# Performance work log

Hardware: AMD Instinct MI355X
Metric: run time of the kernel (lower is better)

Reference implementation:

```python
"""Hybrid chunk-causal streaming-encoder layer with parallel head groups.

Each layer: pre-RMSNorm -> ONE combined input projection whose columns are
partitioned between two head groups -> group A: sparse attention over keys
chosen by a lightweight token indexer (DSA style) ; group B: multi-head latent
attention with low-rank compressed KV and a decoupled rotary key (DeepSeek-V3
style) -> each group output multiplied by its own SiLU gate path (Mamba-style
widening) -> concatenation over head groups -> ONE output projection ->
residual add.

Inputs : x (BATCH, SEQ, D_MODEL) float32 plus per-layer stacked parameters.
Output : (BATCH, SEQ, D_MODEL) float32.
All mixing is chunk-causal with CHUNK = 64: query t may read key s iff
s < (t // CHUNK + 1) * CHUNK.
"""
import jax, jax.numpy as jnp
from jax import lax
import numpy as np

D_MODEL = 1024
BATCH = 16
SEQ = 2048
DEPTH = 1

CHUNK = 64
ROPE_THETA = 10000.0
RMS_EPS = 1e-6
NEG_INF = -1e30

A_HEADS = 8
A_HEAD_DIM = 64
A_WIDTH = A_HEADS * A_HEAD_DIM
IDX_HEADS = 8
IDX_DIM = 64
IDX_ROPE_DIM = 32
TOPK_MAX = 256
SPARSE_Q_BLOCK = 32

B_HEADS = 8
B_NOPE_DIM = 64
B_ROPE_DIM = 32
B_QK_DIM = B_NOPE_DIM + B_ROPE_DIM
B_V_DIM = 64
B_WIDTH = B_HEADS * B_V_DIM
Q_LORA = 384
KV_LORA = 256
DENSE_Q_BLOCK = 128

D_MIX = A_WIDTH + B_WIDTH
IN_SPLITS = (A_WIDTH, A_WIDTH, A_WIDTH, A_WIDTH, IDX_HEADS * IDX_DIM, IDX_DIM, IDX_HEADS,
             Q_LORA, KV_LORA, B_ROPE_DIM, B_WIDTH)
D_IN = 4 * A_WIDTH + IDX_HEADS * IDX_DIM + IDX_DIM + IDX_HEADS + Q_LORA + KV_LORA + B_ROPE_DIM + B_WIDTH


def rms_norm(x, g):
    xf = x.astype(jnp.float32)
    y = xf * lax.rsqrt(jnp.mean(xf * xf, axis=-1, keepdims=True) + RMS_EPS)
    return (y * g.astype(jnp.float32)).astype(x.dtype)


def rope(x, pos):
    d = x.shape[-1]
    half = d // 2
    freqs = jnp.power(ROPE_THETA, -jnp.arange(half, dtype=jnp.float32) * 2.0 / d)
    ang = pos.astype(jnp.float32)[:, None] * freqs[None, :]
    cos = jnp.cos(ang)[None, :, None, :]
    sin = jnp.sin(ang)[None, :, None, :]
    xf = x.astype(jnp.float32)
    x1, x2 = xf[..., :half], xf[..., half:]
    return jnp.concatenate([x1 * cos - x2 * sin, x2 * cos + x1 * sin], axis=-1).astype(x.dtype)


def chunk_limit(pos):
    return (pos // CHUNK + 1) * CHUNK


def indexer_sparse_attention(q, k, v, q_idx, k_idx, w_idx, pos):
    """q,k,v (B,S,H,dh); q_idx (B,S,Hi,Di); k_idx (B,S,Di); w_idx (B,S,Hi).
    Indexer I[t,s] = sum_h w[t,h] relu(q_idx[t,h].k_idx[s]); each query keeps the
    top-k admissible keys and attends over the gathered keys/values."""
    B, S, H, dh = q.shape
    topk = min(TOPK_MAX, S // 4)
    nblk = S // SPARSE_Q_BLOCK
    key_pos = jnp.arange(S, dtype=jnp.int32)
    idx_scale = (IDX_DIM * IDX_HEADS) ** -0.5
    att_scale = dh ** -0.5

    def to_blocks(a):
        return jnp.moveaxis(a.reshape(B, nblk, SPARSE_Q_BLOCK, *a.shape[2:]), 1, 0)

    def block(args):
        qb, qib, wb, pb = args
        limit = chunk_limit(pb)
        rel = jax.nn.relu(jnp.einsum('bqhd,bsd->bqhs', qib, k_idx).astype(jnp.float32))
        score = jnp.einsum('bqhs,bqh->bqs', rel, wb.astype(jnp.float32)) * idx_scale
        admissible = key_pos[None, :] < limit[:, None]
        score = jnp.where(admissible[None], score, NEG_INF)
        _, sel = lax.top_k(score, topk)
        valid = sel < limit[None, :, None]
        k_sel = jax.vmap(lambda kb, ib: kb[ib])(k, sel)
        v_sel = jax.vmap(lambda vb, ib: vb[ib])(v, sel)
        logits = jnp.einsum('bqhd,bqkhd->bhqk', qb, k_sel).astype(jnp.float32) * att_scale
        logits = jnp.where(valid[:, None], logits, NEG_INF)
        p = jax.nn.softmax(logits, axis=-1).astype(v.dtype)
        return jnp.einsum('bhqk,bqkhd->bqhd', p, v_sel)

    out = lax.map(block, (to_blocks(q), to_blocks(q_idx), to_blocks(w_idx),
                          pos.reshape(nblk, SPARSE_Q_BLOCK)))
    return jnp.moveaxis(out, 0, 1).reshape(B, S, H, dh)


def chunk_causal_attention(q, k, v, pos):
    """q,k (B,S,H,dq); v (B,S,H,dv); block-causal chunk mask, 128-query blocks."""
    B, S, H, dq = q.shape
    dv = v.shape[-1]
    nblk = S // DENSE_Q_BLOCK
    scale = dq ** -0.5

    def block(args):
        qb, pb = args
        logits = jnp.einsum('bqhd,bshd->bhqs', qb, k).astype(jnp.float32) * scale
        mask = pos[None, :] < chunk_limit(pb)[:, None]
        logits = jnp.where(mask[None, None], logits, NEG_INF)
        p = jax.nn.softmax(logits, axis=-1).astype(v.dtype)
        return jnp.einsum('bhqs,bshd->bqhd', p, v)

    qbl = jnp.moveaxis(q.reshape(B, nblk, DENSE_Q_BLOCK, H, dq), 1, 0)
    out = lax.map(block, (qbl, pos.reshape(nblk, DENSE_Q_BLOCK)))
    return jnp.moveaxis(out, 0, 1).reshape(B, S, H, dv)


def setup_inputs(seed: int = 0) -> dict:
    key = jax.random.key(seed)
    ks = jax.random.split(key, 12)
    f32 = jnp.float32

    def gain(k, n):
        return 1.0 + 0.02 * jax.random.normal(k, (DEPTH, n), f32)

    x = jax.random.normal(ks[0], (BATCH, SEQ, D_MODEL), f32)
    norm_gain = gain(ks[1], D_MODEL)
    w_in = jax.random.normal(ks[2], (DEPTH, D_MODEL, D_IN), f32) * D_MODEL ** -0.5
    a_q_norm = gain(ks[3], A_HEAD_DIM)
    a_k_norm = gain(ks[4], A_HEAD_DIM)
    b_q_latent_norm = gain(ks[5], Q_LORA)
    b_kv_latent_norm = gain(ks[6], KV_LORA)
    w_uq = jax.random.normal(ks[7], (DEPTH, Q_LORA, B_HEADS * B_QK_DIM), f32) * Q_LORA ** -0.5
    w_ukv = jax.random.normal(ks[8], (DEPTH, KV_LORA, B_HEADS * (B_NOPE_DIM + B_V_DIM)), f32) * KV_LORA ** -0.5
    b_q_norm = gain(ks[9], B_QK_DIM)
    b_k_norm = gain(ks[10], B_QK_DIM)
    w_out = jax.random.normal(ks[11], (DEPTH, D_MIX, D_MODEL), f32) * D_MIX ** -0.5
    return {"x": x, "norm_gain": norm_gain, "w_in": w_in, "a_q_norm": a_q_norm,
            "a_k_norm": a_k_norm, "b_q_latent_norm": b_q_latent_norm,
            "b_kv_latent_norm": b_kv_latent_norm, "w_uq": w_uq, "w_ukv": w_ukv,
            "b_q_norm": b_q_norm, "b_k_norm": b_k_norm, "w_out": w_out}


def reference(x, norm_gain, w_in, a_q_norm, a_k_norm, b_q_latent_norm, b_kv_latent_norm,
              w_uq, w_ukv, b_q_norm, b_k_norm, w_out):
    B, S, _ = x.shape
    pos = jnp.arange(S, dtype=jnp.int32)
    offsets = [int(o) for o in np.cumsum(IN_SPLITS)[:-1]]
    h = x
    for l in range(DEPTH):
        xn = rms_norm(h, norm_gain[l])
        proj = xn @ w_in[l]
        (q_a, k_a, v_a, g_a, q_i, k_i, w_i,
         c_q, c_kv, k_rope, g_b) = jnp.split(proj, offsets, axis=-1)

        q_a = rope(rms_norm(q_a.reshape(B, S, A_HEADS, A_HEAD_DIM), a_q_norm[l]), pos)
        k_a = rope(rms_norm(k_a.reshape(B, S, A_HEADS, A_HEAD_DIM), a_k_norm[l]), pos)
        v_a = v_a.reshape(B, S, A_HEADS, A_HEAD_DIM)
        q_i = q_i.reshape(B, S, IDX_HEADS, IDX_DIM)
        q_i = jnp.concatenate([rope(q_i[..., :IDX_ROPE_DIM], pos), q_i[..., IDX_ROPE_DIM:]], axis=-1)
        k_i = k_i[:, :, None, :]
        k_i = jnp.concatenate([rope(k_i[..., :IDX_ROPE_DIM], pos), k_i[..., IDX_ROPE_DIM:]], axis=-1)[:, :, 0, :]
        o_a = indexer_sparse_attention(q_a, k_a, v_a, q_i, k_i, w_i, pos)

        q_b = (rms_norm(c_q, b_q_latent_norm[l]) @ w_uq[l]).reshape(B, S, B_HEADS, B_QK_DIM)
        kv = (rms_norm(c_kv, b_kv_latent_norm[l]) @ w_ukv[l]).reshape(B, S, B_HEADS, B_NOPE_DIM + B_V_DIM)
        k_nope, v_b = kv[..., :B_NOPE_DIM], kv[..., B_NOPE_DIM:]
        k_rope_h = jnp.broadcast_to(k_rope[:, :, None, :], (B, S, B_HEADS, B_ROPE_DIM))
        k_b = jnp.concatenate([k_nope, k_rope_h], axis=-1)
        q_b = rms_norm(q_b, b_q_norm[l])
        k_b = rms_norm(k_b, b_k_norm[l])
        q_b = jnp.concatenate([q_b[..., :B_NOPE_DIM], rope(q_b[..., B_NOPE_DIM:], pos)], axis=-1)
        k_b = jnp.concatenate([k_b[..., :B_NOPE_DIM], rope(k_b[..., B_NOPE_DIM:], pos)], axis=-1)
        o_b = chunk_causal_attention(q_b, k_b, v_b, pos)

        mixed = jnp.concatenate([o_a.reshape(B, S, A_WIDTH) * jax.nn.silu(g_a),
                                 o_b.reshape(B, S, B_WIDTH) * jax.nn.silu(g_b)], axis=-1)
        h = h + mixed @ w_out[l]
    return h
```

## Files before the change

kernel.hip:

```cpp
#include <hip/hip_runtime.h>
#include <cstdint>
#include <cstdio>

constexpr int BATCH = 16, SEQ = 2048, DMODEL = 1024, MTOK = BATCH * SEQ;
constexpr int NP = 3840;
constexpr int C_QA = 0, C_KA = 512, C_VA = 1024, C_GA = 1536, C_QI = 2048, C_GB = 2560, C_CQ = 3072, C_CKV = 3456, C_KI = 3712, C_KR = 3776, C_WI = 3808;
constexpr int D_IN_OLD = 3816;
constexpr float RMS_EPS = 1e-6f;
constexpr float LOG2E = 1.4426950408889634f;
constexpr float C2A = 0.125f * LOG2E;
constexpr float C2B = 0.10206207261596575f * LOG2E;

constexpr size_t MiB = 1u << 20;
constexpr size_t WS_CTL = 0;
constexpr size_t WS_WIN = 2 * MiB;
constexpr size_t WS_WUQ = 10 * MiB;
constexpr size_t WS_WUKV = 11 * MiB;
constexpr size_t WS_WOUT = 12 * MiB;
constexpr size_t WS_ROPE = 14 * MiB;
constexpr size_t WS_XN = 16 * MiB;
constexpr size_t WS_MIXED = WS_XN;
constexpr size_t WS_PROJ = 80 * MiB;
constexpr size_t WS_QB = 320 * MiB;
constexpr size_t WS_KVR = 368 * MiB;
constexpr size_t WS_KB = 432 * MiB;
constexpr size_t WS_MASK = 480 * MiB;
constexpr size_t WS_END = 488 * MiB;

typedef unsigned short bf16;
typedef short bf16x8_t __attribute__((ext_vector_type(8)));
typedef short s16x4_t __attribute__((ext_vector_type(4)));
typedef float f32x16_t __attribute__((ext_vector_type(16)));
typedef float f32x4_t __attribute__((ext_vector_type(4)));
typedef unsigned u32x4_t __attribute__((ext_vector_type(4)));
typedef unsigned u32x2_t __attribute__((ext_vector_type(2)));
#define LAS __attribute__((address_space(3)))

__device__ __forceinline__ unsigned f2bf(float f) { unsigned u = __builtin_bit_cast(unsigned, f); return (u + 0x7fffu + ((u >> 16) & 1u)) >> 16; }
__device__ __forceinline__ unsigned pk2(float lo, float hi) { return f2bf(lo) | (f2bf(hi) << 16); }
__device__ __forceinline__ float bflo(unsigned u) { return __builtin_bit_cast(float, u << 16); }
__device__ __forceinline__ float bfhi(unsigned u) { return __builtin_bit_cast(float, u & 0xffff0000u); }
__device__ __forceinline__ float bf2f(bf16 b) { return __builtin_bit_cast(float, (unsigned)b << 16); }
__device__ __forceinline__ int crow(int r, int hi) { return (r & 3) + 8 * (r >> 2) + 4 * hi; }

__device__ __forceinline__ int opaque_tid() { int t = (int)threadIdx.x; asm volatile("" : "+v"(t)); return t; }

namespace pg8 {
#define PG8_LAS __attribute__((address_space(3)))
typedef unsigned short bf16_t;
typedef short bf16x8 __attribute__((ext_vector_type(8)));
typedef float f32x4 __attribute__((ext_vector_type(4)));
typedef unsigned u32x4 __attribute__((ext_vector_type(4)));
constexpr int BM = 256, BK = 64, HALF = 128, HTB = HALF * BK * 2  , STAGE_BYTES = 8 * HTB, NXCD = 8, WGM = 8;

__host__ __device__ __forceinline__ int lds_byte(int r, int c) { const int st = (r >> 4) * 2 + (c >> 5), rr = r & 15, cc = c & 31, ob = rr * 64 + cc * 2; return st * 1024 + (ob ^ (((ob >> 9) & 1) << 5)); }
__host__ __device__ __forceinline__ void stage_rc(int b, int& R, int& C) { const int st = b / 1024, sb = b % 1024, swz = sb ^ (((sb >> 9) & 1) << 5); R = (st >> 1) * 16 + swz / 64; C = (st & 1) * 32 + (swz % 64) / 2; }
__host__ __device__ __forceinline__ int perm32(int rho) { const int n = rho >> 4, i = rho & 15; return 8 * (i >> 2) + 4 * n + (i & 3); }

struct Unit { int pm, pn; };
struct Gemm { const bf16_t* A; const bf16_t* Bt; int M, N, K, lda; };

struct StaticOrder {
    int nM, nN, nwg, G, c;
    __host__ __device__ void init(int M, int N, int G_, int c_) { nM = M / BM; nN = N / BM; nwg = nM * nN; G = G_; c = c_; }
    __host__ __device__ bool next(int i, Unit& u) const {
        const long L = (long)i * G + c; if (L >= nwg) return false;
        int wgid = (int)L; { const int q = nwg / NXCD, r = nwg % NXCD, xcd = wgid % NXCD, off = wgid / NXCD; wgid = (xcd < r ? xcd * (q + 1) : r * (q + 1) + (xcd - r) * q) + off; }
        const int nig = WGM * nN, gid = wgid / nig, fm = gid * WGM, gsz = (nM - fm) < WGM ? (nM - fm) : WGM;
        u.pm = fm + ((wgid % nig) % gsz); u.pn = (wgid % nig) / gsz; return true;
    }
    __device__ __forceinline__ void a_ready(const Unit&) const {}
    __device__ __forceinline__ void done(const Unit&) const {}
};

__device__ __forceinline__ unsigned cvt_pk_bf16(float lo, float hi) { unsigned r; asm volatile("v_cvt_pk_bf16_f32 %0, %1, %2" : "=v"(r) : "v"(lo), "v"(hi)); return r; }
typedef float f32x2 __attribute__((ext_vector_type(2)));
__device__ __forceinline__ f32x2 gelu_pk(f32x2 v) {
    const f32x2 av = __builtin_elementwise_abs(v), d = av * 0.2316418882f + 1.0f;
    f32x2 t; t.x = __builtin_amdgcn_rcpf(d.x); t.y = __builtin_amdgcn_rcpf(d.y);
    f32x2 q = t * 0.5307027145f + (-0.7265760135f); q = q * t + 0.7107068705f; q = q * t + (-0.142248368f); q = q * t + 0.127414796f; q = q * t;
    const f32x2 s = (v * v) * (-0.72134752044f);
    f32x2 e; e.x = __builtin_amdgcn_exp2f(s.x); e.y = __builtin_amdgcn_exp2f(s.y);
    const f32x2 m = v * (q * e), r = v - m;
    f32x2 o; o.x = v.x < 0.f ? m.x : r.x; o.y = v.y < 0.f ? m.y : r.y; return o;
}

template <int ACT  > struct EpiBf16 {
    static constexpr bool PERM = true, AFTER_DRAIN = false; static_assert(ACT == 0 || ACT == 1, "EpiBf16: ACT is 0 (none) or 1 (gelu_pk)");
    bf16_t* O; int ldc; const float* bias; int split_cols; size_t split_stride; float scale0;
    __device__ __forceinline__ void operator()(const f32x4 (&acc)[2][2][4][2], const Unit& u, int wr, int wc, int fr, int fq) const {
        const int row0 = u.pm * BM + wr * 64 + fr; int colt = u.pn * BM; bf16_t* base = O;
        float sc = 1.f; if (split_cols) { const int t = colt / split_cols; base += (size_t)t * split_stride; colt -= t * split_cols; if (t == 0) sc = scale0; }
        const int col0 = colt + wc * 32 + 8 * fq, bcol0 = u.pn * BM + wc * 32 + 8 * fq;
        f32x4 bv[2][2];
#pragma unroll
        for (int bj = 0; bj < 2; ++bj)
#pragma unroll
            for (int n = 0; n < 2; ++n) bv[bj][n] = bias ? *(const f32x4*)(bias + bcol0 + bj * HALF + 4 * n) : (f32x4){0.f, 0.f, 0.f, 0.f};
#pragma unroll
        for (int ai = 0; ai < 2; ++ai)
#pragma unroll
            for (int m = 0; m < 4; ++m) { bf16_t* rowp = base + (size_t)(row0 + ai * HALF + m * 16) * ldc + col0;
#pragma unroll
                for (int bj = 0; bj < 2; ++bj) { f32x4 v0 = acc[ai][bj][m][0] + bv[bj][0], v1 = acc[ai][bj][m][1] + bv[bj][1];
                    if (ACT == 1) { f32x2 a = gelu_pk((f32x2){v0[0], v0[1]}), b = gelu_pk((f32x2){v0[2], v0[3]}), c = gelu_pk((f32x2){v1[0], v1[1]}), d = gelu_pk((f32x2){v1[2], v1[3]});
                        v0 = (f32x4){a.x, a.y, b.x, b.y}; v1 = (f32x4){c.x, c.y, d.x, d.y}; }
                    v0 = v0 * sc; v1 = v1 * sc; u32x4 w; w.x = cvt_pk_bf16(v0[0], v0[1]); w.y = cvt_pk_bf16(v0[2], v0[3]); w.z = cvt_pk_bf16(v1[0], v1[1]); w.w = cvt_pk_bf16(v1[2], v1[3]);
                    *(u32x4*)(rowp + bj * HALF) = w; } }
    }
};
template <class Epi, class Sched, bool ALIGN_EPI = false, bool SP2 = false>
__device__ __forceinline__ void gemm_phase(PG8_LAS unsigned char* lds, const Gemm g, const Sched& S, const Epi& E) {
    const int tid = opaque_tid(), wid = __builtin_amdgcn_readfirstlane(tid >> 6), lane = tid & 63, wr = wid >> 2, wc = wid & 3, fr = lane & 15, fq = lane >> 4;
    const int K = g.K, nt = K / BK, lda = g.lda;
    unsigned voffA[2], voffB[2];
#pragma unroll
    for (int i = 0; i < 2; ++i) { int R, C; stage_rc(tid * 16 + i * 8192, R, C); const int Rb = Epi::PERM ? ((R & ~31) + perm32(R & 31)) : R;
        voffA[i] = (unsigned)(R * lda + C) * 2u; voffB[i] = (unsigned)(Rb * K + C) * 2u; }
    const size_t kstep = (size_t)(BK * 2);
    const size_t hstepA = (size_t)HALF * lda * 2, hstepB = (size_t)HALF * K * 2;
    const size_t tstepA = 2 * hstepA, tstepB = 2 * hstepB;
    const unsigned ldsw = (unsigned)wid * 1024u;
    const int aoff = lds_byte(wr * 64 + fr, fq * 8), boff = lds_byte(wc * 32 + fr, fq * 8);
#define PG8_SA(b, h) (((b) * 2 + (h)) * HTB)
#define PG8_SB(b, h) ((4 + (b) * 2 + (h)) * HTB)
#define PG8_STAGE(bufoff, gbase, voff) do { _Pragma("unroll") for (int _i = 0; _i < 2; ++_i) \
        __builtin_amdgcn_global_load_lds((const unsigned*)((const char*)(gbase) + (voff)[_i]), (PG8_LAS unsigned*)(lds + (bufoff) + ldsw + _i * 8192), 16, 0, 0); } while (0)
#define PG8_LDA(dst, b, h) do { _Pragma("unroll") for (int m = 0; m < 4; ++m) _Pragma("unroll") for (int k = 0; k < 2; ++k) dst[m][k] = *(const PG8_LAS bf16x8*)(lds + PG8_SA(b, h) + aoff + m * 2048 + k * 1024); } while (0)
#define PG8_LDB(dst, b, h) do { _Pragma("unroll") for (int n = 0; n < 2; ++n) _Pragma("unroll") for (int k = 0; k < 2; ++k) dst[n][k] = *(const PG8_LAS bf16x8*)(lds + PG8_SB(b, h) + boff + n * 2048 + k * 1024); } while (0)
#define PG8_MMA(ai, bj, At, Bt) do { __builtin_amdgcn_s_setprio(1); _Pragma("unroll") for (int m = 0; m < 4; ++m) _Pragma("unroll") for (int n = 0; n < 2; ++n) _Pragma("unroll") for (int k = 0; k < 2; ++k) \
        acc[ai][bj][m][n] = __builtin_amdgcn_mfma_f32_16x16x32_bf16(Bt[n][k], At[m][k], acc[ai][bj][m][n], 0, 0, 0); __builtin_amdgcn_s_setprio(0); } while (0)
#define PG8_WAIT_V(n) asm volatile("s_waitcnt vmcnt(" #n ")" ::: "memory")
#define PG8_WAIT_L(n) asm volatile("s_waitcnt lgkmcnt(" #n ")" ::: "memory")
#define PG8_BAR __builtin_amdgcn_s_barrier()
#define PG8_SCHED __builtin_amdgcn_sched_barrier(0)
    Unit cur, nxt; int ui = 0;
    if (!S.next(0, cur)) return;
    f32x4 acc[2][2][4][2];
#pragma unroll
    for (int a = 0; a < 2; ++a)
#pragma unroll
        for (int b = 0; b < 2; ++b)
#pragma unroll
            for (int m = 0; m < 4; ++m)
#pragma unroll
                for (int n = 0; n < 2; ++n) acc[a][b][m][n] = (f32x4){0.f, 0.f, 0.f, 0.f};
    bf16x8 At[4][2], B0[2][2], B1[2][2];
    const char* cA = (const char*)g.A + (size_t)cur.pm * tstepA; const char* cB = (const char*)g.Bt + (size_t)cur.pn * tstepB;
    S.a_ready(cur);
    if constexpr (SP2) {
        PG8_STAGE(PG8_SB(0, 0), cB, voffB); PG8_STAGE(PG8_SB(0, 1), cB + hstepB, voffB); PG8_STAGE(PG8_SA(0, 0), cA, voffA); PG8_STAGE(PG8_SA(0, 1), cA + hstepA, voffA);
        if (wr == 1) PG8_BAR;
        PG8_WAIT_V(2); PG8_BAR;
        PG8_STAGE(PG8_SB(1, 0), cB + kstep, voffB); PG8_STAGE(PG8_SA(1, 0), cA + kstep, voffA); PG8_STAGE(PG8_SB(1, 1), cB + hstepB + kstep, voffB);
        PG8_WAIT_V(6); PG8_BAR;
    } else {
        PG8_STAGE(PG8_SB(0, 0), cB, voffB); PG8_STAGE(PG8_SA(0, 0), cA, voffA); PG8_STAGE(PG8_SB(0, 1), cB + hstepB, voffB); PG8_STAGE(PG8_SA(0, 1), cA + hstepA, voffA);
        if (wr == 1) PG8_BAR;
        PG8_WAIT_V(4); PG8_BAR;
        PG8_STAGE(PG8_SB(1, 0), cB + kstep, voffB); PG8_STAGE(PG8_SA(1, 0), cA + kstep, voffA); PG8_STAGE(PG8_SB(1, 1), cB + hstepB + kstep, voffB);
        PG8_WAIT_V(6); PG8_BAR;
    }
    for (;;) {
        const bool has_next = S.next(ui + 1, nxt);
        const char* nA = has_next ? (const char*)g.A + (size_t)nxt.pm * tstepA : cA; const char* nB = has_next ? (const char*)g.Bt + (size_t)nxt.pn * tstepB : cB;
        for (int t = 0; t < nt; t += 2) {
            const bool last = (t == nt - 2);
            const char* a1 = cA + (size_t)(t + 1) * kstep;
            const char* a2 = last ? nA : cA + (size_t)(t + 2) * kstep; const char* b2 = last ? nB : cB + (size_t)(t + 2) * kstep;
            const char* a3 = a2 + kstep; const char* b3 = b2 + kstep;
            if (last && has_next) S.a_ready(nxt);
            if constexpr (SP2) {
            PG8_LDB(B0, 0, 0); PG8_LDB(B1, 0, 1); PG8_SCHED; PG8_LDA(At, 0, 0); PG8_STAGE(PG8_SA(1, 1), a1 + hstepA, voffA);
            PG8_WAIT_V(8); PG8_WAIT_L(0); PG8_BAR; PG8_MMA(0, 0, At, B0); PG8_MMA(0, 1, At, B1); PG8_BAR; PG8_SCHED;
            PG8_LDA(At, 0, 1); PG8_STAGE(PG8_SB(0, 0), b2, voffB); PG8_STAGE(PG8_SB(0, 1), b2 + hstepB, voffB); PG8_STAGE(PG8_SA(0, 0), a2, voffA);
            PG8_WAIT_V(8); PG8_WAIT_L(0); PG8_BAR; PG8_MMA(1, 0, At, B0); PG8_MMA(1, 1, At, B1); PG8_BAR; PG8_SCHED;
            PG8_LDB(B0, 1, 0); PG8_LDB(B1, 1, 1); PG8_SCHED; PG8_LDA(At, 1, 0); PG8_STAGE(PG8_SA(0, 1), a2 + hstepA, voffA);
            PG8_WAIT_V(8); PG8_WAIT_L(0); PG8_BAR; PG8_MMA(0, 0, At, B0); PG8_MMA(0, 1, At, B1); PG8_BAR; PG8_SCHED;
            PG8_LDA(At, 1, 1); PG8_STAGE(PG8_SB(1, 0), b3, voffB); PG8_STAGE(PG8_SB(1, 1), b3 + hstepB, voffB); PG8_STAGE(PG8_SA(1, 0), a3, voffA);
            PG8_WAIT_V(8); PG8_WAIT_L(0); PG8_BAR; PG8_MMA(1, 0, At, B0); PG8_MMA(1, 1, At, B1); PG8_BAR; PG8_SCHED;
            } else {
            PG8_LDB(B0, 0, 0); PG8_SCHED; PG8_LDA(At, 0, 0); PG8_STAGE(PG8_SA(1, 1), a1 + hstepA, voffA);
            PG8_WAIT_L(8); PG8_BAR; PG8_WAIT_L(0); PG8_MMA(0, 0, At, B0); PG8_BAR; PG8_SCHED;
            PG8_LDB(B1, 0, 1); PG8_STAGE(PG8_SB(0, 0), b2, voffB);
            PG8_BAR; PG8_WAIT_L(0); PG8_MMA(0, 1, At, B1); PG8_BAR;
            PG8_LDA(At, 0, 1); PG8_STAGE(PG8_SA(0, 0), a2, voffA);
            PG8_BAR; PG8_WAIT_L(0); PG8_MMA(1, 0, At, B0); PG8_BAR; PG8_SCHED;
            PG8_STAGE(PG8_SB(0, 1), b2 + hstepB, voffB);
            PG8_WAIT_V(6); PG8_BAR; PG8_MMA(1, 1, At, B1); PG8_BAR;
            PG8_LDB(B0, 1, 0); PG8_SCHED; PG8_LDA(At, 1, 0); PG8_STAGE(PG8_SA(0, 1), a2 + hstepA, voffA);
            PG8_WAIT_L(8); PG8_BAR; PG8_WAIT_L(0); PG8_MMA(0, 0, At, B0); PG8_BAR; PG8_SCHED;
            PG8_LDB(B1, 1, 1); PG8_STAGE(PG8_SB(1, 0), b3, voffB);
            PG8_BAR; PG8_WAIT_L(0); PG8_MMA(0, 1, At, B1); PG8_BAR;
            PG8_LDA(At, 1, 1); PG8_STAGE(PG8_SA(1, 0), a3, voffA);
            PG8_BAR; PG8_WAIT_L(0); PG8_MMA(1, 0, At, B0); PG8_BAR; PG8_SCHED;
            PG8_STAGE(PG8_SB(1, 1), b3 + hstepB, voffB);
            PG8_WAIT_V(6); PG8_BAR; PG8_MMA(1, 1, At, B1); PG8_BAR;
            }
        }
        if constexpr (ALIGN_EPI) { if (wr == 0) PG8_BAR; }
        if constexpr (!Epi::AFTER_DRAIN) { E(acc, cur, wr, wc, fr, fq); S.done(cur); }
        if (!has_next) break;
#pragma unroll
        for (int a = 0; a < 2; ++a)
#pragma unroll
            for (int b = 0; b < 2; ++b)
#pragma unroll
                for (int m = 0; m < 4; ++m)
#pragma unroll
                    for (int n = 0; n < 2; ++n) acc[a][b][m][n] = (f32x4){0.f, 0.f, 0.f, 0.f};
        cur = nxt; cA = nA; cB = nB; ++ui;
        if constexpr (ALIGN_EPI) { if (wr == 1) PG8_BAR; }
    }
    PG8_WAIT_V(0);
    if constexpr (!ALIGN_EPI) { if (wr == 0) PG8_BAR; }
    PG8_BAR;
    if constexpr (Epi::AFTER_DRAIN) { E.fused(acc, cur, wr, wc, fr, fq, lds, wid, lane); S.done(cur); }
#undef PG8_SA
#undef PG8_SB
#undef PG8_STAGE
#undef PG8_LDA
#undef PG8_LDB
#undef PG8_MMA
#undef PG8_WAIT_V
#undef PG8_WAIT_L
#undef PG8_BAR
#undef PG8_SCHED
}
}

#ifndef PG8_SP2
#define PG8_SP2 true
#endif
#ifndef PG8_ALIGN
#define PG8_ALIGN true
#endif

namespace pg8 {
struct EpiResF32 {
    static constexpr bool PERM = false, AFTER_DRAIN = false;
    const float* base; float* out; int ldc;
    __device__ __forceinline__ void operator()(const f32x4 (&acc)[2][2][4][2], const Unit& u, int wr, int wc, int fr, int fq) const {
        const int col0 = u.pn * BM + wc * 32 + 4 * fq;
#pragma unroll
        for (int ai = 0; ai < 2; ++ai)
#pragma unroll
            for (int m = 0; m < 4; ++m) { const size_t off = (size_t)(u.pm * BM + ai * HALF + wr * 64 + m * 16 + fr) * ldc + col0;
#pragma unroll
                for (int bj = 0; bj < 2; ++bj)
#pragma unroll
                    for (int n = 0; n < 2; ++n) { const f32x4 b = *(const f32x4*)(base + off + bj * HALF + n * 16); *(f32x4*)(out + off + bj * HALF + n * 16) = b + acc[ai][bj][m][n]; } }
    }
};
}

constexpr int GEMM_LDS = pg8::STAGE_BYTES;

__device__ __forceinline__ void rope_table_elem(float* ct, float* st, int idx) {
    const int pos = idx >> 5, j = idx & 31;
    const float freq = exp2f(-(float)j * (13.287712379549449f / 32.0f));
    const float ang = (float)pos * freq;
    double rev = (double)ang * 0.15915494309189535;
    rev -= floor(rev);
    const float fr = (float)rev;
    ct[idx] = __builtin_amdgcn_cosf(fr);
    st[idx] = __builtin_amdgcn_sinf(fr);
}

__device__ __forceinline__ int win_src_col(int n) {
    if (n < 2560) return n;
    if (n < 3072) return n - 2560 + 3304;
    if (n < 3456) return n - 3072 + 2632;
    if (n < 3712) return n - 3456 + 3016;
    if (n < 3776) return n - 3712 + 2560;
    if (n < 3808) return n - 3776 + 3272;
    if (n < 3816) return n - 3808 + 2624;
    return -1;
}
__device__ __forceinline__ void wtrans_tile(LAS float* t, const float* __restrict__ W, int K, int Nold, bf16* __restrict__ WT, int n0, int k0, bool remap, int tid) {
    __syncthreads();
    for (int i = tid; i < 4096; i += 512) { const int kk = i >> 6, nn = i & 63; const int n = n0 + nn; const int src = remap ? win_src_col(n) : n;
        t[kk * 65 + nn] = (src >= 0) ? W[(size_t)(k0 + kk) * Nold + src] : 0.f; }
    __syncthreads();
    for (int i = tid; i < 4096; i += 512) { const int nn = i >> 6, kk = i & 63; WT[(size_t)(n0 + nn) * K + k0 + kk] = (bf16)f2bf(t[kk * 65 + nn]); }
}

__device__ __forceinline__ float wave_sum(float v) {
#pragma unroll
    for (int o = 1; o < 64; o <<= 1) v += __shfl_xor(v, o);
    return v;
}
__device__ __forceinline__ void rmsnorm_x_row(const float* __restrict__ x, const float* __restrict__ g, bf16* __restrict__ xn, int row, int lane) {
    const f32x4_t* xr = (const f32x4_t*)(x + (size_t)row * DMODEL) + lane;
    const f32x4_t* gr = (const f32x4_t*)g + lane;
    f32x4_t v[4]; float s = 0.f;
#pragma unroll
    for (int j = 0; j < 4; ++j) { v[j] = xr[64 * j]; s += (v[j].x * v[j].x + v[j].y * v[j].y) + (v[j].z * v[j].z + v[j].w * v[j].w); }
    const float rs = 1.0f / sqrtf(wave_sum(s) * (1.0f / DMODEL) + RMS_EPS);
    u32x2_t* o = (u32x2_t*)(xn + (size_t)row * DMODEL) + lane;
#pragma unroll
    for (int j = 0; j < 4; ++j) { const f32x4_t gg = gr[64 * j]; u32x2_t w; w.x = pk2(v[j].x * rs * gg.x, v[j].y * rs * gg.y); w.y = pk2(v[j].z * rs * gg.z, v[j].w * rs * gg.w); o[64 * j] = w; }
}

__device__ __forceinline__ void post_a_row(bf16* __restrict__ proj, const float* __restrict__ aq_g, const float* __restrict__ ak_g,
                                           const float* __restrict__ cq_g, const float* __restrict__ ckv_g, const float* __restrict__ ropec, const float* __restrict__ ropes, int row, int lane) {
    const int pos = row & (SEQ - 1);
    bf16* p = proj + (size_t)row * NP;
    const float* cs = ropec + pos * 32; const float* sn = ropes + pos * 32;
    const int h = lane >> 3, j = lane & 7;
#pragma unroll
    for (int which = 0; which < 2; ++which) {
        bf16* base = p + (which ? C_KA : C_QA) + 64 * h;
        const float* g = which ? ak_g : aq_g;
        const u32x2_t r1 = *(const u32x2_t*)(base + 4 * j), r2 = *(const u32x2_t*)(base + 32 + 4 * j);
        float x1[4] = {bflo(r1.x), bfhi(r1.x), bflo(r1.y), bfhi(r1.y)}, x2[4] = {bflo(r2.x), bfhi(r2.x), bflo(r2.y), bfhi(r2.y)};
        float ss = 0.f;
#pragma unroll
        for (int i = 0; i < 4; ++i) ss += x1[i] * x1[i] + x2[i] * x2[i];
        ss += __shfl_xor(ss, 1); ss += __shfl_xor(ss, 2); ss += __shfl_xor(ss, 4);
        const float rs = 1.0f / sqrtf(ss * (1.0f / 64.0f) + RMS_EPS);
        const float sc = which ? 1.0f : C2A;
        float o1[4], o2[4];
#pragma unroll
        for (int i = 0; i < 4; ++i) { const int d = 4 * j + i; const float a = x1[i] * rs * g[d], b = x2[i] * rs * g[d + 32]; const float c = cs[d], s = sn[d];
            o1[i] = (a * c - b * s) * sc; o2[i] = (b * c + a * s) * sc; }
        u32x2_t w1, w2; w1.x = pk2(o1[0], o1[1]); w1.y = pk2(o1[2], o1[3]); w2.x = pk2(o2[0], o2[1]); w2.y = pk2(o2[2], o2[3]);
        *(u32x2_t*)(base + 4 * j) = w1; *(u32x2_t*)(base + 32 + 4 * j) = w2;
    }
    {
        bf16* base = p + C_QI + 64 * h;
        const unsigned r1 = *(const unsigned*)(base + 2 * j), r2 = *(const unsigned*)(base + 16 + 2 * j);
        const float a0 = bflo(r1), a1 = bfhi(r1), b0 = bflo(r2), b1 = bfhi(r2);
        const float c0 = cs[4 * j], s0 = sn[4 * j], c1 = cs[4 * j + 2], s1 = sn[4 * j + 2];
        *(unsigned*)(base + 2 * j) = pk2(a0 * c0 - b0 * s0, a1 * c1 - b1 * s1);
        *(unsigned*)(base + 16 + 2 * j) = pk2(b0 * c0 + a0 * s0, b1 * c1 + a1 * s1);
    }
    if (lane < 8) {
        bf16* base = p + C_KI;
        const unsigned r1 = *(const unsigned*)(base + 2 * j), r2 = *(const unsigned*)(base + 16 + 2 * j);
        const float a0 = bflo(r1), a1 = bfhi(r1), b0 = bflo(r2), b1 = bfhi(r2);
        const float c0 = cs[4 * j], s0 = sn[4 * j], c1 = cs[4 * j + 2], s1 = sn[4 * j + 2];
        *(unsigned*)(base + 2 * j) = pk2(a0 * c0 - b0 * s0, a1 * c1 - b1 * s1);
        *(unsigned*)(base + 16 + 2 * j) = pk2(b0 * c0 + a0 * s0, b1 * c1 + a1 * s1);
    }
    {
        unsigned* base = (unsigned*)(p + C_CQ + 6 * lane);
        const unsigned r0 = base[0], r1 = base[1], r2 = base[2];
        float v[6] = {bflo(r0), bfhi(r0), bflo(r1), bfhi(r1), bflo(r2), bfhi(r2)};
        float ss = 0.f;
#pragma unroll
        for (int i = 0; i < 6; ++i) ss += v[i] * v[i];
        const float rs = 1.0f / sqrtf(wave_sum(ss) * (1.0f / 384.0f) + RMS_EPS);
        const float* g = cq_g + 6 * lane;
        base[0] = pk2(v[0] * rs * g[0], v[1] * rs * g[1]); base[1] = pk2(v[2] * rs * g[2], v[3] * rs * g[3]); base[2] = pk2(v[4] * rs * g[4], v[5] * rs * g[5]);
    }
    {
        u32x2_t* base = (u32x2_t*)(p + C_CKV + 4 * lane);
        const u32x2_t r = *base;
        float v[4] = {bflo(r.x), bfhi(r.x), bflo(r.y), bfhi(r.y)};
        float ss = (v[0] * v[0] + v[1] * v[1]) + (v[2] * v[2] + v[3] * v[3]);
        const float rs = 1.0f / sqrtf(wave_sum(ss) * (1.0f / 256.0f) + RMS_EPS);
        const float* g = ckv_g + 4 * lane;
        u32x2_t w; w.x = pk2(v[0] * rs * g[0], v[1] * rs * g[1]); w.y = pk2(v[2] * rs * g[2], v[3] * rs * g[3]);
        *base = w;
    }
}

__device__ __forceinline__ void post_b_row(bf16* __restrict__ qb, const bf16* __restrict__ kvr, const bf16* __restrict__ proj, bf16* __restrict__ kb,
                                           const float* __restrict__ bq_g, const float* __restrict__ bk_g, const float* __restrict__ ropec, const float* __restrict__ ropes, int row, int lane) {
    const int pos = row & (SEQ - 1);
    const float* cs = ropec + pos * 32; const float* sn = ropes + pos * 32;
    const int h = lane >> 3, j = lane & 7;
    const float c0 = cs[4 * j], s0 = sn[4 * j], c1 = cs[4 * j + 2], s1 = sn[4 * j + 2];
#pragma unroll
    for (int which = 0; which < 2; ++which) {
        const bf16* nsrc = which ? (kvr + (size_t)row * 1024 + 128 * h + 8 * j) : (qb + (size_t)row * 768 + 96 * h + 8 * j);
        const bf16* rsrc = which ? (proj + (size_t)row * NP + C_KR + 2 * j) : (qb + (size_t)row * 768 + 96 * h + 64 + 2 * j);
        const float* g = which ? bk_g : bq_g;
        const u32x4_t rn = *(const u32x4_t*)nsrc;
        const unsigned r1 = *(const unsigned*)rsrc, r2 = *(const unsigned*)(rsrc + 16);
        float v[8] = {bflo(rn.x), bfhi(rn.x), bflo(rn.y), bfhi(rn.y), bflo(rn.z), bfhi(rn.z), bflo(rn.w), bfhi(rn.w)};
        const float a0 = bflo(r1), a1 = bfhi(r1), b0 = bflo(r2), b1 = bfhi(r2);
        float ss = (a0 * a0 + a1 * a1) + (b0 * b0 + b1 * b1);
#pragma unroll
        for (int i = 0; i < 8; ++i) ss += v[i] * v[i];
        ss += __shfl_xor(ss, 1); ss += __shfl_xor(ss, 2); ss += __shfl_xor(ss, 4);
        const float rs = 1.0f / sqrtf(ss * (1.0f / 96.0f) + RMS_EPS);
        const float sc = which ? 1.0f : C2B;
        u32x4_t wn;
        { const float* gn = g + 8 * j; const float q = rs * sc;
          wn.x = pk2(v[0] * q * gn[0], v[1] * q * gn[1]); wn.y = pk2(v[2] * q * gn[2], v[3] * q * gn[3]); wn.z = pk2(v[4] * q * gn[4], v[5] * q * gn[5]); wn.w = pk2(v[6] * q * gn[6], v[7] * q * gn[7]); }
        const float A0 = a0 * rs * g[64 + 2 * j], A1 = a1 * rs * g[64 + 2 * j + 1], B0 = b0 * rs * g[80 + 2 * j], B1 = b1 * rs * g[80 + 2 * j + 1];
        const unsigned w1 = pk2((A0 * c0 - B0 * s0) * sc, (A1 * c1 - B1 * s1) * sc), w2 = pk2((B0 * c0 + A0 * s0) * sc, (B1 * c1 + A1 * s1) * sc);
        bf16* dst = which ? (kb + (size_t)row * 768 + 96 * h) : (qb + (size_t)row * 768 + 96 * h);
        *(u32x4_t*)(dst + 8 * j) = wn; *(unsigned*)(dst + 64 + 2 * j) = w1; *(unsigned*)(dst + 80 + 2 * j) = w2;
    }
}

constexpr int IDX_QPITCH = 1040;
constexpr int IDX_LDS = 32 * IDX_QPITCH + 2 * 8 * 32 * 4 + 8 * 32 * 4;
constexpr int TOPK = 256;

__device__ __forceinline__ unsigned sortable_key(float x) { const unsigned u = __builtin_bit_cast(unsigned, x + 0.0f); return (u & 0x80000000u) ? ~u : (u | 0x80000000u); }

__device__ __forceinline__ void indexer_unit(LAS unsigned char* lds, const bf16* __restrict__ proj, unsigned long long* __restrict__ mask, int b, int qb) {
    const int tid = opaque_tid(), lane = tid & 63, w = __builtin_amdgcn_readfirstlane(tid >> 6), r32 = lane & 31, hi = lane >> 5;
    const int L = 64 * ((qb >> 1) + 1), nt32 = L >> 5;
    const int nloc = (nt32 - w + 7) >> 3;
    unsigned long long* mbase = mask + ((size_t)(b * 64 + qb) * 64) * 16;
    if (L <= TOPK) {
        for (int i = 0; i < nloc; ++i) { const int j = w + 8 * i; if (lane < 16) mbase[(size_t)j * 16 + lane] = ~0ull; }
        return;
    }
    const size_t row0 = (size_t)b * SEQ + 32 * qb;
    __syncthreads();
    for (int c = tid; c < 32 * 64; c += 512) { const int r = c >> 6, ch = c & 63;
        *(LAS u32x4_t*)(lds + r * IDX_QPITCH + ch * 16) = *(const u32x4_t*)(proj + (row0 + r) * NP + C_QI + ch * 8); }
    LAS float* wl = (LAS float*)(lds + 32 * IDX_QPITCH + 2048);
    if (tid < 256) { const int q = tid & 31, hh = tid >> 5; wl[hh * 32 + q] = bf2f(proj[(row0 + q) * NP + C_WI + hh]); }
    __syncthreads();
    unsigned key[8][16];
    const LAS unsigned char* qrow = lds + r32 * IDX_QPITCH + hi * 16;
#pragma unroll
    for (int i = 0; i < 8; ++i) {
        if (i < nloc) {
            const int j = w + 8 * i;
            const bf16* kp = proj + ((size_t)b * SEQ + 32 * j + r32) * NP + C_KI + 8 * hi;
            bf16x8_t kf[4];
#pragma unroll
            for (int s = 0; s < 4; ++s) kf[s] = *(const bf16x8_t*)(kp + 16 * s);
            f32x16_t tot;
#pragma unroll
            for (int r = 0; r < 16; ++r) tot[r] = 0.f;
#pragma unroll 1
            for (int h = 0; h < 8; ++h) {
                const float wh = wl[h * 32 + r32];
                f32x16_t acc;
#pragma unroll
                for (int r = 0; r < 16; ++r) acc[r] = 0.f;
#pragma unroll
                for (int s = 0; s < 4; ++s) { const bf16x8_t qf = *(const LAS bf16x8_t*)(qrow + (64 * h + 16 * s) * 2); acc = __builtin_amdgcn_mfma_f32_32x32x16_bf16(kf[s], qf, acc, 0, 0, 0); }
#pragma unroll
                for (int r = 0; r < 16; ++r) tot[r] = fmaf(wh, fmaxf(acc[r], 0.f), tot[r]);
            }
#pragma unroll
            for (int r = 0; r < 16; ++r) key[i][r] = sortable_key(tot[r]);
            __builtin_amdgcn_sched_barrier(0);
        } else {
#pragma unroll
            for (int r = 0; r < 16; ++r) key[i][r] = 0u;
        }
    }
    LAS int* cnts = (LAS int*)(lds + 32 * IDX_QPITCH);
    int step = 0;
#define IDX_REDUCE(cntvar, totvar) do { int c_ = (cntvar); c_ += __shfl_xor(c_, 32); const int buf_ = (step & 1) * 256; ++step; \
        if (lane < 32) cnts[buf_ + w * 32 + lane] = c_; __syncthreads(); int t_ = 0; _Pragma("unroll") for (int ww = 0; ww < 8; ++ww) t_ += cnts[buf_ + ww * 32 + r32]; (totvar) = t_; } while (0)
    unsigned T = 0u;
    for (int bit = 31; bit >= 0; --bit) {
        const unsigned cand = T | (1u << bit);
        int cnt = 0;
#pragma unroll
        for (int i = 0; i < 8; ++i) if (i < nloc) {
#pragma unroll
            for (int r = 0; r < 16; ++r) cnt += (key[i][r] >= cand) ? 1 : 0; }
        int tot; IDX_REDUCE(cnt, tot);
        if (tot >= TOPK) T = cand;
    }
    int cgt = 0, ceq = 0;
#pragma unroll
    for (int i = 0; i < 8; ++i) if (i < nloc) {
#pragma unroll
        for (int r = 0; r < 16; ++r) { cgt += (key[i][r] > T) ? 1 : 0; ceq += (key[i][r] == T) ? 1 : 0; } }
    int tgt, teq; IDX_REDUCE(cgt, tgt); IDX_REDUCE(ceq, teq);
    const int need = TOPK - tgt;
    int X = 1 << 20;
    if (__any(teq > need)) {
        X = 0;
        for (int bit = 10; bit >= 0; --bit) {
            const int cand = X | (1 << bit);
            int cnt = 0;
#pragma unroll
            for (int i = 0; i < 8; ++i) if (i < nloc) {
                const int ti = cand - 32 * (w + 8 * i) - 4 * hi;
#pragma unroll
                for (int r = 0; r < 16; ++r) cnt += (key[i][r] == T && ((r & 3) + 8 * (r >> 2)) < ti) ? 1 : 0; }
            int tot; IDX_REDUCE(cnt, tot);
            if (tot < need) X = cand;
        }
    }
#undef IDX_REDUCE
#pragma unroll
    for (int i = 0; i < 8; ++i) if (i < nloc) {
        const int j = w + 8 * i;
        const int xi = X - 32 * j - 4 * hi;
        unsigned long long mine = 0ull;
#pragma unroll
        for (int r = 0; r < 16; ++r) {
            const bool sel = (key[i][r] > T) || (key[i][r] == T && ((r & 3) + 8 * (r >> 2)) <= xi);
            const unsigned long long bal = __ballot(sel);
            if (lane == r) mine = bal; }
        if (lane < 16) mbase[(size_t)j * 16 + lane] = mine;
    }
}

struct AttnArgs { const bf16* Q; const bf16* K; const bf16* V; const bf16* G; bf16* O; const unsigned long long* mask; int qpitch, qhs, kpitch, khs, vpitch, vhs, gpitch, ocol; };

template <int DQK> struct AttnCfg { static constexpr int KP = (DQK + 8) * 2, VP = 192, K_OFF = 0, V_OFF = 64 * KP, WS_OFF = V_OFF + 64 * VP, LDS = WS_OFF + 8 * 64 * 4; };

template <int DQK, bool MASKED>
__device__ __forceinline__ void attn_unit8(LAS unsigned char* lds, const AttnArgs& a, int b, int h, int q0) {
    typedef AttnCfg<DQK> C;
    const int tid = opaque_tid(), lane = tid & 63, w = __builtin_amdgcn_readfirstlane(tid >> 6), r32 = lane & 31, hi = lane >> 5;
    const size_t rowb = (size_t)b * SEQ;
    const int qw = q0 + 32 * w, ntw = (qw >> 6) + 1, nt = (q0 >> 6) + 4;
    constexpr int NS = DQK / 16;
    bf16x8_t qf[NS];
    { const bf16* qp = a.Q + (rowb + qw + r32) * a.qpitch + h * a.qhs + 8 * hi;
#pragma unroll
      for (int s = 0; s < NS; ++s) qf[s] = *(const bf16x8_t*)(qp + 16 * s); }
    f32x16_t o0, o1;
#pragma unroll
    for (int r = 0; r < 16; ++r) { o0[r] = 0.f; o1[r] = 0.f; }
    float m = -INFINITY, l = 0.f;
    LAS float* wsf = (LAS float*)(lds + C::WS_OFF) + w * 64;
    const bf16* Kh = a.K + rowb * a.kpitch + h * a.khs; const bf16* Vh = a.V + rowb * a.vpitch + h * a.vhs;
    const unsigned long long* mrow = MASKED ? a.mask + ((size_t)(b * 64 + (qw >> 5)) * 64) * 16 : nullptr;
    const LAS unsigned char* kfrag = lds + C::K_OFF + r32 * C::KP + hi * 16;
    const LAS unsigned char* vfrag = lds + C::V_OFF + (4 * hi + ((lane & 15) >> 2)) * C::VP + (16 * ((lane >> 4) & 1) + 4 * (lane & 3)) * 2;
    for (int t = 0; t < nt; ++t) {
        __syncthreads();
        constexpr int KCH = DQK / 8;
        for (int c = tid; c < 64 * KCH; c += 512) { const int r = c / KCH, ch = c % KCH;
            *(LAS u32x4_t*)(lds + C::K_OFF + r * C::KP + ch * 16) = *(const u32x4_t*)(Kh + (size_t)(64 * t + r) * a.kpitch + ch * 8); }
        for (int c = tid; c < 64 * 8; c += 512) { const int r = c >> 3, ch = c & 7;
            *(LAS u32x4_t*)(lds + C::V_OFF + r * C::VP + ch * 16) = *(const u32x4_t*)(Vh + (size_t)(64 * t + r) * a.vpitch + ch * 8); }
        __syncthreads();
        if (t < ntw) {
            f32x16_t p0, p1;
#pragma unroll
            for (int r = 0; r < 16; ++r) { p0[r] = 0.f; p1[r] = 0.f; }
#pragma unroll
            for (int s = 0; s < NS; ++s) {
                const bf16x8_t k0 = *(const LAS bf16x8_t*)(kfrag + s * 32), k1 = *(const LAS bf16x8_t*)(kfrag + 32 * C::KP + s * 32);
                p0 = __builtin_amdgcn_mfma_f32_32x32x16_bf16(k0, qf[s], p0, 0, 0, 0);
                p1 = __builtin_amdgcn_mfma_f32_32x32x16_bf16(k1, qf[s], p1, 0, 0, 0);
            }
            if (MASKED) {
                const unsigned long long* mw = mrow + (size_t)(2 * t) * 16;
#pragma unroll
                for (int r = 0; r < 16; ++r) { const unsigned long long w0 = mw[r], w1 = mw[16 + r];
                    if (!((w0 >> lane) & 1ull)) p0[r] = -INFINITY;
                    if (!((w1 >> lane) & 1ull)) p1[r] = -INFINITY; }
            }
            float mx = fmaxf(p0[0], p1[0]);
#pragma unroll
            for (int r = 1; r < 16; ++r) mx = fmaxf(mx, fmaxf(p0[r], p1[r]));
            mx = fmaxf(mx, __shfl_xor(mx, 32));
            const float mnew = fmaxf(m, mx), muse = (mnew == -INFINITY) ? 0.f : mnew;
            const float alpha = __builtin_amdgcn_exp2f(m - muse);
            float rs = 0.f;
#pragma unroll
            for (int r = 0; r < 16; ++r) { p0[r] = __builtin_amdgcn_exp2f(p0[r] - muse); p1[r] = __builtin_amdgcn_exp2f(p1[r] - muse); rs += p0[r] + p1[r]; }
            rs += __shfl_xor(rs, 32);
            l = l * alpha + rs; m = mnew;
            if (hi == 0) wsf[r32] = alpha;
            asm volatile("s_waitcnt lgkmcnt(0)" ::: "memory");
#pragma unroll
            for (int r = 0; r < 16; ++r) { const float f = wsf[crow(r, hi)]; o0[r] *= f; o1[r] *= f; }
            bf16x8_t pa[4];
#pragma unroll
            for (int k = 0; k < 4; ++k) { u32x4_t pw;
#pragma unroll
                for (int i = 0; i < 4; ++i) { const float lo = (k < 2) ? p0[8 * (k & 1) + 2 * i] : p1[8 * (k & 1) + 2 * i], hh = (k < 2) ? p0[8 * (k & 1) + 2 * i + 1] : p1[8 * (k & 1) + 2 * i + 1]; pw[i] = pk2(lo, hh); }
                pa[k] = __builtin_bit_cast(bf16x8_t, pw); }
#pragma unroll
            for (int k = 0; k < 4; ++k) {
#pragma unroll
                for (int db = 0; db < 2; ++db) {
                    const LAS unsigned char* vp = vfrag + (16 * k) * C::VP + db * 64;
                    const s16x4_t lo = __builtin_bit_cast(s16x4_t, __builtin_amdgcn_ds_read_tr16_b64_v4i16((LAS s16x4_t*)vp));
                    const s16x4_t hh = __builtin_bit_cast(s16x4_t, __builtin_amdgcn_ds_read_tr16_b64_v4i16((LAS s16x4_t*)(vp + 8 * C::VP)));
                    const bf16x8_t vb = (bf16x8_t){lo[0], lo[1], lo[2], lo[3], hh[0], hh[1], hh[2], hh[3]};
                    if (db == 0) o0 = __builtin_amdgcn_mfma_f32_32x32x16_bf16(pa[k], vb, o0, 0, 0, 0);
                    else o1 = __builtin_amdgcn_mfma_f32_32x32x16_bf16(pa[k], vb, o1, 0, 0, 0);
                }
            }
        }
    }
    asm volatile("s_waitcnt lgkmcnt(0)" ::: "memory");
    if (hi == 0) wsf[32 + r32] = l;
    asm volatile("s_waitcnt lgkmcnt(0)" ::: "memory");
#pragma unroll
    for (int r = 0; r < 16; ++r) {
        const int row = qw + crow(r, hi);
        const float inv = 1.0f / wsf[32 + crow(r, hi)];
        const bf16* gp = a.G + (rowb + row) * a.gpitch + 64 * h;
        bf16* op = a.O + (rowb + row) * 1024 + a.ocol + 64 * h;
        const float g0 = bf2f(gp[r32]), g1 = bf2f(gp[32 + r32]);
        const float s0 = g0 / (1.0f + __expf(-g0)), s1 = g1 / (1.0f + __expf(-g1));
        op[r32] = (bf16)f2bf(o0[r] * inv * s0); op[32 + r32] = (bf16)f2bf(o1[r] * inv * s1);
    }
}
namespace fa {
using bf16x8=__attribute__((ext_vector_type(8)))short;
using s16x4=__attribute__((ext_vector_type(4)))short;
using f32x16=__attribute__((ext_vector_type(16)))float;
using u32x4=__attribute__((ext_vector_type(4)))unsigned;
constexpr int SEQ=2048,D=64;
constexpr int NW=8,QBLK=32,QB=QBLK*NW,KVBLK=64,NQB=SEQ/QB;
__device__ __forceinline__ int crow(int r,int hi){return (r&3)+8*(r>>2)+4*hi;}
#define SBAR() __builtin_amdgcn_sched_barrier(0)
__device__ __forceinline__ void allneg(f32x16&p0,f32x16&p1){
  const float NEG=-INFINITY;
  #pragma unroll
  for(int r=0;r<16;++r){p0[r]=NEG;p1[r]=NEG;}
}

constexpr int NSLOT=3, SLOTB=8192, SLOTKMAX=12288;
constexpr int LDS_K=0, LDS_V=NSLOT*SLOTKMAX, LDS_WS=LDS_V+NSLOT*SLOTB, LDS_OST=LDS_WS+NW*64*4, LDS_BYTES=LDS_OST+NW*4096;
__device__ __forceinline__ void glds16(const void*gsrc,unsigned lds_dst){unsigned keep;
  asm volatile("s_mov_b32 %0, m0\n\ts_mov_b32 m0, %2\n\ts_nop 0\n\tglobal_load_lds_dwordx4 %1, off\n\ts_mov_b32 m0, %0":"=&s"(keep):"v"(gsrc),"s"(lds_dst):"memory");}
__device__ __forceinline__ float max3f(float a,float b,float c){float r;asm("v_max3_f32 %0, %1, %2, %3":"=v"(r):"v"(a),"v"(b),"v"(c));return r;}
__device__ __forceinline__ float max2f(float a,float b){float r;asm("v_max_f32_e32 %0, %1, %2":"=v"(r):"v"(a),"v"(b));return r;}
__device__ __forceinline__ float fadd_s(float a,float b){float r;asm("v_add_f32_e32 %0, %1, %2":"=v"(r):"v"(a),"v"(b));return r;}
__device__ __forceinline__ float fsub_s(float a,float b){float r;asm("v_sub_f32_e32 %0, %1, %2":"=v"(r):"v"(a),"v"(b));return r;}
typedef float f32x2_t __attribute__((ext_vector_type(2))); typedef __bf16 bf16x2_t __attribute__((ext_vector_type(2)));
__device__ __forceinline__ unsigned cvtpk_s(float lo,float hi){f32x2_t v={lo,hi};bf16x2_t b=__builtin_convertvector(v,bf16x2_t);return __builtin_bit_cast(unsigned,b);}
#define WAIT_BAR(N) asm volatile("s_waitcnt vmcnt(" #N ") lgkmcnt(0)\n\ts_barrier":::"memory")

template<int NS> __device__ __forceinline__ void qkt(f32x16&p0,f32x16&p1,const char*Kslot,const bf16x8*qr,int r32,int hi){
  const char*kb=Kslot+hi*1024+r32*16;
  #pragma unroll
  for(int d0=0;d0<NS;++d0){
    const bf16x8 b0=*reinterpret_cast<const bf16x8*>(kb+d0*2048);
    const bf16x8 b1=*reinterpret_cast<const bf16x8*>(kb+d0*2048+512);
    if(d0==0){p0=__builtin_amdgcn_mfma_f32_32x32x16_bf16(b0,qr[0],f32x16{},0,0,0);p1=__builtin_amdgcn_mfma_f32_32x32x16_bf16(b1,qr[0],f32x16{},0,0,0);}
    else{p0=__builtin_amdgcn_mfma_f32_32x32x16_bf16(b0,qr[d0],p0,0,0,0);p1=__builtin_amdgcn_mfma_f32_32x32x16_bf16(b1,qr[d0],p1,0,0,0);}}
}
typedef __attribute__((address_space(3))) const char* lds_cptr;
typedef short v4i16_t __attribute__((ext_vector_type(4)));
template<int NS> __device__ __forceinline__ void kloadN(bf16x8*kf,lds_cptr kp){
  #pragma unroll
  for(int d0=0;d0<NS;++d0){ kf[2*d0]=*(const __attribute__((address_space(3))) bf16x8*)(kp+d0*2048); kf[2*d0+1]=*(const __attribute__((address_space(3))) bf16x8*)(kp+d0*2048+512); }
}
__device__ __forceinline__ void kload2(bf16x8*kf,lds_cptr kp,int j){ kf[2*j]=*(const __attribute__((address_space(3))) bf16x8*)(kp+j*2048); kf[2*j+1]=*(const __attribute__((address_space(3))) bf16x8*)(kp+j*2048+512); }
__device__ __forceinline__ s16x4 vtr(lds_cptr p){ return __builtin_bit_cast(s16x4,__builtin_amdgcn_ds_read_tr16_b64_v4i16((__attribute__((address_space(3))) v4i16_t*)p)); }
__device__ __forceinline__ float rowmax(const f32x16&p0,const f32x16&p1){
  float a=max3f(p0[0],p0[1],p1[0]),b=max3f(p0[2],p0[3],p1[1]);a=max3f(a,p1[2],p1[3]);
  #pragma unroll
  for(int r=4;r<16;r+=4){a=max3f(a,p0[r],p0[r+1]);b=max3f(b,p0[r+2],p0[r+3]);a=max3f(a,p1[r],p1[r+1]);b=max3f(b,p1[r+2],p1[r+3]);}
  const float m=max2f(a,b);
  auto rr=__builtin_amdgcn_permlane32_swap(__float_as_uint(m),__float_as_uint(m),false,false);
  return max2f(__uint_as_float(rr[0]),__uint_as_float(rr[1]));
}
__device__ __forceinline__ void pv(f32x16*o,int vb,bf16x8 pa0,bf16x8 pa1,bf16x8 pa2,bf16x8 pa3){
  #pragma unroll
  for(int d0=0;d0<2;++d0){s16x4 lo[4],hi[4];
    #pragma unroll
    for(int ks=0;ks<4;++ks){
      asm volatile("ds_read_b64_tr_b16 %0,%1 offset:%c2":"=&v"(lo[ks]):"v"(vb),"i"(d0*4096+ks*1024):"memory");
      asm volatile("ds_read_b64_tr_b16 %0,%1 offset:%c2":"=&v"(hi[ks]):"v"(vb),"i"(d0*4096+ks*1024+512):"memory");}
    asm volatile("s_waitcnt lgkmcnt(0)":::"memory");SBAR();
    #define PK(k) (bf16x8){lo[k][0],lo[k][1],lo[k][2],lo[k][3],hi[k][0],hi[k][1],hi[k][2],hi[k][3]}
    o[d0]=__builtin_amdgcn_mfma_f32_32x32x16_bf16(pa0,PK(0),o[d0],0,0,0);
    o[d0]=__builtin_amdgcn_mfma_f32_32x32x16_bf16(pa1,PK(1),o[d0],0,0,0);
    o[d0]=__builtin_amdgcn_mfma_f32_32x32x16_bf16(pa2,PK(2),o[d0],0,0,0);
    o[d0]=__builtin_amdgcn_mfma_f32_32x32x16_bf16(pa3,PK(3),o[d0],0,0,0);
    #undef PK
  }
}

#ifndef ATTN_STORE16
#define ATTN_STORE16(p,v) (*(u32x4*)(p)=(v))
#endif
template<int THRL,bool SEL,int NS> __device__ __forceinline__ void attn_unit(int b,int h,int qb,const AttnArgs&a,char*shm){
  const int tid=opaque_tid(),lane=tid&63,r32=lane&31,hi=lane>>5; const int wid=__builtin_amdgcn_readfirstlane(tid>>6);
  const long rowbase=(long)b*SEQ; const int q0=qb*QB;
  const long qpitch=a.qpitch,kpitch=a.kpitch,vpitch=a.vpitch;
  const bf16*Qw=a.Q+(rowbase+q0+wid*QBLK)*qpitch+h*a.qhs;
  const bf16*Kh=a.K+rowbase*kpitch+h*a.khs,*Vh=a.V+rowbase*vpitch+h*a.vhs;
  typedef const __attribute__((address_space(4))) unsigned long long* cmask_t;
  const cmask_t mrow=SEL?(cmask_t)(a.mask+((size_t)(b*64+(q0>>5)+wid)*64)*16):(cmask_t)nullptr;
  unsigned long long mk[32];
  const unsigned lds0=(unsigned)(uintptr_t)shm;
  float*wsf=(float*)(shm+LDS_WS)+wid*64;
  const bf16*ksrc=Kh+(long)lane*kpitch+wid*8;
  const bf16*vsrc=Vh+(long)(16*(wid&3)+(lane>>2))*vpitch+(wid>>2)*32+(lane&3)*8;
  const unsigned kdst=lds0+LDS_K+wid*1024, vdst=lds0+LDS_V+wid*1024;
  const bf16*ksrc2=Kh+(long)lane*kpitch+(8+(wid&3))*8; const unsigned kdst2=lds0+LDS_K+(8+(wid&3))*1024;
  #define KS(sl) (((sl)>>2)*NS)
  #define DMA_K(t,slot) do{ glds16(ksrc+(long)(t)*KVBLK*kpitch,(unsigned)__builtin_amdgcn_readfirstlane(kdst+KS(slot))); if constexpr(NS==6) glds16(ksrc2+(long)(t)*KVBLK*kpitch,(unsigned)__builtin_amdgcn_readfirstlane(kdst2+KS(slot))); }while(0)
  #define WB2() do{ if constexpr(NS==6){WAIT_BAR(3);}else{WAIT_BAR(2);} }while(0)
  #define DMA_V(t,slot) glds16(vsrc+(long)(t)*KVBLK*vpitch,(unsigned)__builtin_amdgcn_readfirstlane(vdst+(slot)))
  const int vb0=(int)(lds0+LDS_V)+((lane>>4)&1)*32+(lane&3)*8+(4*hi+((lane&15)>>2))*64;
  const char*Kbase=shm+LDS_K; bf16x8 kf[2*NS];
  const lds_cptr shm3=(lds_cptr)shm; const lds_cptr kp0=shm3+LDS_K+hi*1024+r32*16; const lds_cptr vp0=shm3+LDS_V+((lane>>4)&1)*32+(lane&3)*8+(4*hi+((lane&15)>>2))*64;
  const int NT=(q0+QB)/KVBLK;
  DMA_K(0,0);DMA_V(0,0);DMA_K(1,SLOTB);
  bf16x8 qr[NS];
  #pragma unroll
  for(int d0=0;d0<NS;++d0)qr[d0]=*reinterpret_cast<const bf16x8*>(&Qw[(long)r32*qpitch+d0*16+hi*8]);
  float l_reg=0.f;f32x16 o[2];o[0]=f32x16{};o[1]=f32x16{};
  const int qrel=wid*QBLK+r32;
  #define CMASK(P0,P1,t) do{int jb_=(t)-(NT-4); if(jb_>(wid>>1))allneg(P0,P1);}while(0)
  #define MKLOAD(t) do{ if constexpr(SEL){ const cmask_t mw_=mrow+(long)(t)*32; _Pragma("unroll") for(int r=0;r<32;++r)mk[r]=mw_[r]; } }while(0)
  #define MKZ(X,B,WB) do{ if constexpr(SEL){ _Pragma("unroll") for(int r=0;r<4;++r)X[(B)+r]=__builtin_amdgcn_inverse_ballot_w64(mk[(WB)+(B)+r])?X[(B)+r]:0.f; } }while(0)
  #define START(P0,P1) do{ _Pragma("unroll") for(int r=0;r<16;++r)P0[r]=__builtin_amdgcn_exp2f(P0[r]); }while(0)
  #define RESC() do{}while(0)
  f32x16 pA0,pA1,pB0,pB1;
  int sl_prev=0,sl_cur=0,sl_next=SLOTB;
  #define ROT() do{sl_prev=sl_cur;sl_cur=sl_next;sl_next=(sl_next==(NSLOT-1)*SLOTB)?0:sl_next+SLOTB;}while(0)
  MKLOAD(0);
  DMA_K(2,2*SLOTB);
  if constexpr(NS==6){WAIT_BAR(5);}else{WAIT_BAR(3);}
  qkt<NS>(pA0,pA1,Kbase,qr,r32,hi);asm volatile("s_nop 15\n\ts_nop 7":"+v"(pA0),"+v"(pA1));CMASK(pA0,pA1,0);
  START(pA0,pA1);
  _Pragma("unroll") for(int r=0;r<16;++r)pA1[r]=__builtin_amdgcn_exp2f(pA1[r]);
  MKZ(pA0,0,0);MKZ(pA0,4,0);MKZ(pA0,8,0);MKZ(pA0,12,0);MKZ(pA1,0,16);MKZ(pA1,4,16);MKZ(pA1,8,16);MKZ(pA1,12,16);
  WAIT_BAR(0);
  DMA_K(3,0);DMA_V(1,SLOTB);
  ROT();
  kloadN<NS>(kf,kp0+KS(sl_cur));
  WB2();
  s16x4 vlo[8],vhi[8]; u32x4 pw0,pw1,pw2,pw3;
  #define PKW(P,B) cvtpk_s(P[B],P[B+1])
  #define PAF(k) __builtin_bit_cast(bf16x8,pw##k)
  #define VFR(i) (bf16x8){vlo[i][0],vlo[i][1],vlo[i][2],vlo[i][3],vhi[i][0],vhi[i][1],vhi[i][2],vhi[i][3]}
  #define PIN(x) asm volatile("":"+v"(x))
  #define MX3(a,b,c) __builtin_fmaxf(__builtin_fmaxf((a),(b)),(c))
  #define GAPA(MF,A0,A1,A2,A3,W0,W1,PW) do{ MF; sacc+=A0; sacc+=A1; sacc+=A2; sacc+=A3; PIN(sacc); W0; W1; PIN(PW); SBAR(); }while(0)
  #define EX(v) __builtin_amdgcn_exp2f(v)
  #define GAPB(MF,X,B,WB) do{ MF; X[B]=EX(X[B]); X[B+1]=EX(X[B+1]); X[B+2]=EX(X[B+2]); X[B+3]=EX(X[B+3]); MKZ(X,B,WB); PIN(X); SBAR(); }while(0)
  #define VRD(i) do{ vlo[i]=vtr(vp_+(((i)>>2)*4096+((i)&3)*1024)); vhi[i]=vtr(vp_+(((i)>>2)*4096+((i)&3)*1024+512)); }while(0)
  #define KRD(G,j) do{ if(G){ kload2(kf,kp0+KS(sl_next),j); SBAR(); } }while(0)
  #define KRD6(G,j) do{ if constexpr(NS==6){ KRD(G,j); } }while(0)
  #define STEP(C0,C1,P0,P1,t,GK,GV,GL) do{ SBAR(); MKLOAD(t); \
    const lds_cptr vp_=vp0+sl_prev; \
    VRD(0); SBAR(); float sacc=(P0[0]+P0[1]); \
    GAPA(C0=__builtin_amdgcn_mfma_f32_32x32x16_bf16(kf[0],qr[0],f32x16{},0,0,0), P0[2],P0[3],P0[4],P0[5],     pw0[0]=PKW(P0,0), pw0[1]=PKW(P0,2), pw0); \
    VRD(4); SBAR(); GAPA(C1=__builtin_amdgcn_mfma_f32_32x32x16_bf16(kf[1],qr[0],f32x16{},0,0,0), P0[6],P0[7],P0[8],P0[9],     pw0[2]=PKW(P0,4), pw0[3]=PKW(P0,6), pw0); \
    VRD(1); SBAR(); GAPA(C0=__builtin_amdgcn_mfma_f32_32x32x16_bf16(kf[2],qr[1],C0,0,0,0),   P0[10],P0[11],P0[12],P0[13], pw1[0]=PKW(P0,8), pw1[1]=PKW(P0,10), pw1); \
    VRD(5); SBAR(); GAPA(C1=__builtin_amdgcn_mfma_f32_32x32x16_bf16(kf[3],qr[1],C1,0,0,0),   P0[14],P0[15],P1[0],P1[1],   pw1[2]=PKW(P0,12),pw1[3]=PKW(P0,14), pw1); \
    VRD(2); SBAR(); GAPA(C0=__builtin_amdgcn_mfma_f32_32x32x16_bf16(kf[4],qr[2],C0,0,0,0),   P1[2],P1[3],P1[4],P1[5],     pw2[0]=PKW(P1,0), pw2[1]=PKW(P1,2), pw2); \
    VRD(6); SBAR(); GAPA(C1=__builtin_amdgcn_mfma_f32_32x32x16_bf16(kf[5],qr[2],C1,0,0,0),   P1[6],P1[7],P1[8],P1[9],     pw2[2]=PKW(P1,4), pw2[3]=PKW(P1,6), pw2); \
    VRD(3); SBAR(); GAPA(C0=__builtin_amdgcn_mfma_f32_32x32x16_bf16(kf[6],qr[3],C0,0,0,0),   P1[10],P1[11],P1[12],P1[13], pw3[0]=PKW(P1,8), pw3[1]=PKW(P1,10), pw3); \
    VRD(7); SBAR(); GAPA(C1=__builtin_amdgcn_mfma_f32_32x32x16_bf16(kf[7],qr[3],C1,0,0,0),   P1[14],P1[15],0.f,0.f,       pw3[2]=PKW(P1,12),pw3[3]=PKW(P1,14), pw3); \
    if constexpr(NS==6){ C0=__builtin_amdgcn_mfma_f32_32x32x16_bf16(kf[8],qr[4],C0,0,0,0); C1=__builtin_amdgcn_mfma_f32_32x32x16_bf16(kf[9],qr[4],C1,0,0,0); \
      C0=__builtin_amdgcn_mfma_f32_32x32x16_bf16(kf[10],qr[5],C0,0,0,0); C1=__builtin_amdgcn_mfma_f32_32x32x16_bf16(kf[11],qr[5],C1,0,0,0); SBAR(); } \
    l_reg+=sacc; \
    if(GK){DMA_K((t)+3,sl_cur);} if(GV){DMA_V((t)+1,sl_next);} \
    CMASK(C0,C1,t); \
    SBAR(); \
    GAPB(o[0]=__builtin_amdgcn_mfma_f32_32x32x16_bf16(PAF(0),VFR(0),o[0],0,0,0), C0,0,0); \
    GAPB(o[1]=__builtin_amdgcn_mfma_f32_32x32x16_bf16(PAF(0),VFR(4),o[1],0,0,0), C0,4,0); \
    KRD(GL,0); GAPB(o[0]=__builtin_amdgcn_mfma_f32_32x32x16_bf16(PAF(1),VFR(1),o[0],0,0,0), C0,8,0); \
    KRD(GL,1); GAPB(o[1]=__builtin_amdgcn_mfma_f32_32x32x16_bf16(PAF(1),VFR(5),o[1],0,0,0), C0,12,0); \
    KRD(GL,2); GAPB(o[0]=__builtin_amdgcn_mfma_f32_32x32x16_bf16(PAF(2),VFR(2),o[0],0,0,0), C1,0,16); \
    KRD(GL,3); GAPB(o[1]=__builtin_amdgcn_mfma_f32_32x32x16_bf16(PAF(2),VFR(6),o[1],0,0,0), C1,4,16); \
    KRD6(GL,4); GAPB(o[0]=__builtin_amdgcn_mfma_f32_32x32x16_bf16(PAF(3),VFR(3),o[0],0,0,0), C1,8,16); \
    KRD6(GL,5); GAPB(o[1]=__builtin_amdgcn_mfma_f32_32x32x16_bf16(PAF(3),VFR(7),o[1],0,0,0), C1,12,16); \
    }while(0)
  int t=1;
  #undef CMASK
  #define CMASK(P0,P1,t) do{}while(0)
  for(;t+5<NT;t+=2){
    STEP(pB0,pB1,pA0,pA1,t,true,true,true);     WB2(); RESC(); ROT();
    STEP(pA0,pA1,pB0,pB1,t+1,true,true,true);   WB2(); RESC(); ROT();
  }
  #undef CMASK
  #define CMASK(P0,P1,t) do{int jb_=(t)-(NT-4); if(jb_>(wid>>1))allneg(P0,P1);}while(0)
  #define ENDW(tt) do{ if((tt)+3<NT){WB2();} else if((tt)+2<NT){WAIT_BAR(1);} else {WAIT_BAR(0);} }while(0)
  for(;t+1<NT;t+=2){
    STEP(pB0,pB1,pA0,pA1,t,(t+3<NT),(t+1<NT),(t+1<NT));       ENDW(t);   RESC(); ROT();
    STEP(pA0,pA1,pB0,pB1,t+1,(t+4<NT),(t+2<NT),(t+2<NT));     ENDW(t+1); RESC(); ROT();
  }
  STEP(pB0,pB1,pA0,pA1,NT-1,false,false,false); RESC();
  { float sacc=pB0[0]+pB0[1]; _Pragma("unroll") for(int r=2;r<16;++r)sacc+=pB0[r]; _Pragma("unroll") for(int r=0;r<16;++r)sacc+=pB1[r]; l_reg+=sacc;
    pw0=(u32x4){PKW(pB0,0),PKW(pB0,2),PKW(pB0,4),PKW(pB0,6)};pw1=(u32x4){PKW(pB0,8),PKW(pB0,10),PKW(pB0,12),PKW(pB0,14)};pw2=(u32x4){PKW(pB1,0),PKW(pB1,2),PKW(pB1,4),PKW(pB1,6)};pw3=(u32x4){PKW(pB1,8),PKW(pB1,10),PKW(pB1,12),PKW(pB1,14)};
    SBAR(); pv(o,vb0+sl_cur,PAF(0),PAF(1),PAF(2),PAF(3)); }
  #undef PKW
  #undef PAF
  #undef VFR
  #undef PIN
  #undef MX3
  #undef GAPA
  #undef GAPB
  #undef EX
  #undef VRD
  #undef KRD
  #undef KRD6
  #undef STEP
  #undef ENDW
  {auto rr=__builtin_amdgcn_permlane32_swap(__float_as_uint(l_reg),__float_as_uint(l_reg),false,false);l_reg=__uint_as_float(rr[0])+__uint_as_float(rr[1]);}
  if(hi==0)wsf[32+r32]=l_reg;asm volatile("s_waitcnt lgkmcnt(0)":::"memory");
  float rli[16];
  #pragma unroll
  for(int r=0;r<16;++r)rli[r]=__builtin_amdgcn_rcpf(wsf[32+crow(r,hi)]);
  bf16*Ow=a.O+(rowbase+q0+wid*QBLK)*1024+a.ocol+h*D;
  const bf16*Gw=a.G+(rowbase+q0+wid*QBLK)*(long)a.gpitch+h*D;
  { bf16*stg=(bf16*)(shm+LDS_OST)+wid*2048;
    #pragma unroll
    for(int r=0;r<16;++r){const int orow=crow(r,hi);
      #pragma unroll
      for(int d0=0;d0<2;++d0)stg[orow*64+d0*32+r32]=(bf16)f2bf(o[d0][r]*rli[r]);}
    asm volatile("s_waitcnt lgkmcnt(0)":::"memory");
    #pragma unroll
    for(int i=0;i<4;++i){const int row=i*8+(lane>>3),ch=lane&7; const u32x4 v=*(const u32x4*)(stg+row*64+ch*8);
      const u32x4 g=*(const u32x4*)(Gw+(long)row*a.gpitch+ch*8); u32x4 w;
      #pragma unroll
      for(int e=0;e<4;++e){ const float g0=bflo(g[e]),g1=bfhi(g[e]); const float s0=g0/(1.0f+__expf(-g0)),s1=g1/(1.0f+__expf(-g1)); w[e]=pk2(bflo(v[e])*s0,bfhi(v[e])*s1); }
      ATTN_STORE16(Ow+(long)row*1024+ch*8,w);} }
  asm volatile("s_waitcnt lgkmcnt(0)\n\ts_barrier":::"memory");
  #undef DMA_K
  #undef KS
  #undef WB2
  #undef DMA_V
  #undef CMASK
  #undef MKLOAD
  #undef MKZ
  #undef START
  #undef RESC
  #undef ROT
}
constexpr int ATTN_LDS_BYTES=LDS_BYTES;
#undef SBAR
#undef WAIT_BAR
}
#define XB_TMO      128
#define XB_XCNT(j)  (256  + 64 * (j))
#define XB_XSUB(j)  (1280 + 64 * (j))
#define XB_XGEN(j)  (2304 + 64 * (j))
#define XB_TOP      3328
#define XB_TOPGEN   3392
#define XCD_BAR_WORDS 3456
#define XB_SPIN_CAP (1u << 18)

__device__ __forceinline__ unsigned xb_ld(unsigned* p)              { return __hip_atomic_load(p, __ATOMIC_RELAXED, __HIP_MEMORY_SCOPE_AGENT); }
__device__ __forceinline__ unsigned xb_add(unsigned* p, unsigned v) { return __hip_atomic_fetch_add(p, v, __ATOMIC_RELAXED, __HIP_MEMORY_SCOPE_AGENT); }
__device__ __forceinline__ unsigned xb_xcc_id() { return (unsigned)__builtin_amdgcn_s_getreg((3 << 11) | 20) & 0xFu; }
#define XB_SPIN(cond, bar) do { unsigned _sp = 0; while (cond) { __builtin_amdgcn_s_sleep(1); \
    if ((++_sp & 255u) == 0u) { if (xb_ld(&(bar)[XB_TMO])) break; if (_sp > XB_SPIN_CAP) { atomicAdd(&(bar)[XB_TMO], 1u); break; } } } } while (0)

struct XcdBarrier {
    unsigned* bar; unsigned x;
    volatile LAS unsigned* st;
};

__device__ __forceinline__ XcdBarrier xcd_barrier_post(unsigned* bar, volatile LAS unsigned* st) {
    XcdBarrier b; b.bar = bar; b.x = xb_xcc_id(); b.st = st;
    if (threadIdx.x == 0) (void)xb_add(&bar[XB_XCNT(b.x)], 1u);
    return b;
}
__device__ __forceinline__ void xcd_barrier_complete(unsigned* bar, unsigned x, unsigned& nloc, unsigned& nx) {
    const unsigned G = gridDim.x * gridDim.y * gridDim.z;
    unsigned sum, cnt, mine, sp = 0u;
    for (;;) {
        sum = 0u; cnt = 0u; mine = 0u;
#pragma unroll
        for (unsigned j = 0; j < 16; ++j) { const unsigned c = xb_ld(&bar[XB_XCNT(j)]); sum += c; cnt += (c > 0u) ? 1u : 0u; mine = (j == x) ? c : mine; }
        if (sum == G) break;
        __builtin_amdgcn_s_sleep(1);
        if ((++sp & 255u) == 0u) { if (xb_ld(&bar[XB_TMO])) break; if (sp > XB_SPIN_CAP) { atomicAdd(&bar[XB_TMO], 1u); break; } }
    }
    nloc = mine > 0u ? mine : 1u; nx = cnt > 0u ? cnt : 1u;
}

__device__ __forceinline__ void xcd_barrier(const XcdBarrier& b) {
    asm volatile("s_waitcnt vmcnt(0)" ::: "memory");
    __syncthreads();
    if (threadIdx.x == 0) {
        unsigned* bar = b.bar;
        __builtin_amdgcn_s_waitcnt(0);
        unsigned nloc = b.st[0], nx = b.st[1];
        if (nloc == 0u) { xcd_barrier_complete(bar, b.x, nloc, nx); b.st[0] = nloc; b.st[1] = nx; }
        const unsigned old = xb_add(&bar[XB_XSUB(b.x)], 1u);
        const unsigned gen = old / nloc;
        if (old + 1u == (gen + 1u) * nloc) {
            __builtin_amdgcn_fence(__ATOMIC_RELEASE, "agent");
            asm volatile("s_waitcnt vmcnt(0)" ::: "memory");
            const unsigned og = xb_add(&bar[XB_TOP], 1u);
            const unsigned tg = og / nx;
            if (og + 1u == (tg + 1u) * nx) xb_add(&bar[XB_TOPGEN], 1u);
            else XB_SPIN(xb_ld(&bar[XB_TOPGEN]) == tg, bar);
            __builtin_amdgcn_fence(__ATOMIC_ACQUIRE, "agent");
            xb_add(&bar[XB_XGEN(b.x)], 1u);
            asm volatile("s_waitcnt vmcnt(0)" ::: "memory");
        } else {
            XB_SPIN(xb_ld(&bar[XB_XGEN(b.x)]) == gen, bar);
            __builtin_amdgcn_fence(__ATOMIC_ACQUIRE, "agent");
            asm volatile("s_waitcnt vmcnt(0)" ::: "memory");
        }
    }
    __syncthreads();
}

constexpr int NWAVES = 8;
constexpr int RING_BYTES = 131072;
constexpr int LDSCTL_OFF = RING_BYTES, MISC_OFF = LDSCTL_OFF + 320;
constexpr int LDS_BYTES = 147456;
constexpr int CW_BAR = 4096;
constexpr size_t CTL_ZERO_BYTES = 64 * 1024;
static_assert((CW_BAR + XCD_BAR_WORDS) * 4 <= (int)CTL_ZERO_BYTES, "barrier words inside the memset region");

struct MegaArgs { const float* in[12]; float* out; unsigned char* ws; };

__global__ void __launch_bounds__(NWAVES * 64, 2) mega_fwd(MegaArgs args) {
    extern __shared__ __attribute__((aligned(16))) unsigned char lds_raw[];
    LAS unsigned char* lds = (LAS unsigned char*)lds_raw;
    int tid = opaque_tid(), lane = tid & 63; const int wave = __builtin_amdgcn_readfirstlane(tid >> 6);
    const int G = gridDim.x, bx = blockIdx.x, vcu = (G % 8 == 0) ? (bx % 8) * (G / 8) + bx / 8 : bx;
    unsigned char* ws = args.ws;
    const float* x = args.in[0]; const float* norm_gain = args.in[1]; const float* w_in = args.in[2];
    const float* a_q_norm = args.in[3]; const float* a_k_norm = args.in[4]; const float* b_q_lat = args.in[5]; const float* b_kv_lat = args.in[6];
    const float* w_uq = args.in[7]; const float* w_ukv = args.in[8]; const float* b_q_norm = args.in[9]; const float* b_k_norm = args.in[10];
    const float* w_out = args.in[11];
    bf16* WIN = (bf16*)(ws + WS_WIN); bf16* WUQ = (bf16*)(ws + WS_WUQ); bf16* WUKV = (bf16*)(ws + WS_WUKV); bf16* WOUT = (bf16*)(ws + WS_WOUT);
    float* RC = (float*)(ws + WS_ROPE); float* RS = RC + SEQ * 32;
    bf16* XN = (bf16*)(ws + WS_XN); bf16* MIXED = (bf16*)(ws + WS_MIXED); bf16* PROJ = (bf16*)(ws + WS_PROJ);
    bf16* QB = (bf16*)(ws + WS_QB); bf16* KVR = (bf16*)(ws + WS_KVR); bf16* KB = (bf16*)(ws + WS_KB);
    unsigned long long* MASK = (unsigned long long*)(ws + WS_MASK);

    for (int u = tid; u < (LDS_BYTES - LDSCTL_OFF) / 4; u += NWAVES * 64) ((LAS unsigned*)(lds + LDSCTL_OFF))[u] = 0u;
    __syncthreads();
    XcdBarrier bar = xcd_barrier_post((unsigned*)(ws + WS_CTL) + CW_BAR, (volatile LAS unsigned*)(lds + MISC_OFF) + 8);

    const int gw = vcu * NWAVES + wave, NGW = G * NWAVES;

    for (int i = vcu * 512 + tid; i < SEQ * 32; i += G * 512) rope_table_elem(RC, RS, i);
    {
        constexpr int T_IN = (NP / 64) * 16, T_UQ = 12 * 6, T_UKV = 16 * 4, T_OUT = 16 * 16;
        LAS float* tile = (LAS float*)lds;
        for (int it = vcu; it < T_IN + T_UQ + T_UKV + T_OUT; it += G) {
            int r = it;
            if (r < T_IN) { wtrans_tile(tile, w_in, 1024, D_IN_OLD, WIN, (r % (NP / 64)) * 64, (r / (NP / 64)) * 64, true, tid); continue; } r -= T_IN;
            if (r < T_UQ) { wtrans_tile(tile, w_uq, 384, 768, WUQ, (r % 12) * 64, (r / 12) * 64, false, tid); continue; } r -= T_UQ;
            if (r < T_UKV) { wtrans_tile(tile, w_ukv, 256, 1024, WUKV, (r % 16) * 64, (r / 16) * 64, false, tid); continue; } r -= T_UKV;
            wtrans_tile(tile, w_out, 1024, 1024, WOUT, (r % 16) * 64, (r / 16) * 64, false, tid);
        }
    }
    for (int m = gw; m < MTOK; m += NGW) rmsnorm_x_row(x, norm_gain, XN, m, lane);
    xcd_barrier(bar);

    {
        pg8::Gemm g{XN, WIN, MTOK, NP, 1024, 1024}; pg8::StaticOrder S; S.init(MTOK, NP, G, bx);
        pg8::EpiBf16<0> E{PROJ, NP, nullptr, 0, 0, 1.f};
        pg8::gemm_phase<pg8::EpiBf16<0>, pg8::StaticOrder, true, true>(lds, g, S, E);
    }
    xcd_barrier(bar);

    tid = opaque_tid(); lane = tid & 63;
    for (int m = gw; m < MTOK; m += NGW) post_a_row(PROJ, a_q_norm, a_k_norm, b_q_lat, b_kv_lat, RC, RS, m, lane);
    xcd_barrier(bar);

    {
        pg8::Gemm g{PROJ + C_CQ, WUQ, MTOK, 768, 384, NP}; pg8::StaticOrder S; S.init(MTOK, 768, G, bx);
        pg8::EpiBf16<0> E{QB, 768, nullptr, 0, 0, 1.f};
        pg8::gemm_phase<pg8::EpiBf16<0>, pg8::StaticOrder, true, true>(lds, g, S, E);
    }
    {
        pg8::Gemm g{PROJ + C_CKV, WUKV, MTOK, 1024, 256, NP}; pg8::StaticOrder S; S.init(MTOK, 1024, G, bx);
        pg8::EpiBf16<0> E{KVR, 1024, nullptr, 0, 0, 1.f};
        pg8::gemm_phase<pg8::EpiBf16<0>, pg8::StaticOrder, true, true>(lds, g, S, E);
    }
    for (int p = vcu; p < 512; p += G) {
        const int b = p & 15, qq = p >> 4;
        indexer_unit(lds, PROJ, MASK, b, 63 - qq);
        indexer_unit(lds, PROJ, MASK, b, qq);
    }
    xcd_barrier(bar);

    tid = opaque_tid(); lane = tid & 63;
    for (int m = gw; m < MTOK; m += NGW) post_b_row(QB, KVR, PROJ, KB, b_q_norm, b_k_norm, RC, RS, m, lane);
    xcd_barrier(bar);

    {
        const AttnArgs aA{PROJ + C_QA, PROJ + C_KA, PROJ + C_VA, PROJ + C_GA, MIXED, MASK, NP, 64, NP, 64, NP, 64, NP, 0};
        const AttnArgs aB{QB, KB, KVR + 64, PROJ + C_GB, MIXED, nullptr, 768, 96, 768, 96, 1024, 128, NP, 512};
        for (int p = vcu; p < 512; p += G) {
            const int s = p & 3, h = (p >> 2) & 7, b = p >> 5;
            fa::attn_unit<8, true, 4>(b, h, 7 - s, aA, (char*)lds_raw);
            fa::attn_unit<8, true, 4>(b, h, s, aA, (char*)lds_raw);
            fa::attn_unit<8, false, 6>(b, h, 7 - s, aB, (char*)lds_raw);
            fa::attn_unit<8, false, 6>(b, h, s, aB, (char*)lds_raw);
        }
    }
    xcd_barrier(bar);

    {
        pg8::Gemm g{MIXED, WOUT, MTOK, 1024, 1024, 1024}; pg8::StaticOrder S; S.init(MTOK, 1024, G, bx);
        pg8::EpiResF32 E{x, args.out, 1024};
        pg8::gemm_phase<pg8::EpiResF32, pg8::StaticOrder, true, true>(lds, g, S, E);
    }
}

extern "C" void kernel_launch(void* const* d_in, const int* in_sizes, int n_in, void* d_out, int out_size, void* d_ws, size_t ws_size, hipStream_t stream) {
    static int grid = 0;
    if (grid == 0) {
        if (n_in != 12 || in_sizes[0] != MTOK * DMODEL || out_size != MTOK * DMODEL || ws_size < WS_END) {
            fprintf(stderr, "kernel_launch: unexpected shapes / workspace (n_in %d, in0 %d, out %d, ws %zu)\n", n_in, n_in > 0 ? in_sizes[0] : -1, out_size, ws_size); grid = -1; return; }
        int dev = 0, cus = 0, per_cu = 0;
        if (hipGetDevice(&dev) != hipSuccess || hipDeviceGetAttribute(&cus, hipDeviceAttributeMultiprocessorCount, dev) != hipSuccess) { grid = -1; return; }
        if (hipFuncSetAttribute((const void*)mega_fwd, hipFuncAttributeMaxDynamicSharedMemorySize, LDS_BYTES) != hipSuccess) { fprintf(stderr, "kernel_launch: hipFuncSetAttribute failed\n"); grid = -1; return; }
        if (hipOccupancyMaxActiveBlocksPerMultiprocessor(&per_cu, (const void*)mega_fwd, NWAVES * 64, LDS_BYTES) != hipSuccess || per_cu < 1) {
            fprintf(stderr, "kernel_launch: occupancy query says %d workgroups per CU\n", per_cu); (void)hipGetLastError(); grid = -1; return; }
        grid = cus;
    }
    if (grid < 0) return;
    (void)hipMemsetAsync((char*)d_ws + WS_CTL, 0, CTL_ZERO_BYTES, stream);
    MegaArgs a{};
    for (int i = 0; i < 12; ++i) a.in[i] = (const float*)d_in[i];
    a.out = (float*)d_out; a.ws = (unsigned char*)d_ws;
    hipLaunchKernelGGL(mega_fwd, dim3(grid), dim3(NWAVES * 64), LDS_BYTES, stream, a);
}
```

Before: 1.113 ms.

## Fuse post-projection norms, rope and gating into GEMM and attention epilogues

Removes the separate post_a_row and post_b_row passes and their grid barriers. Per-head RMSNorm, rope and the SiLU gate are now applied in the input-projection GEMM epilogue, using a permuted weight column layout so each wave holds complete heads. Latent RMSNorm gains are folded into the up-projection weights, with per-row sums of squares saved for later rescaling. The B-group K/V normalisation and rope move into the KV GEMM epilogue, and the q-side fixup moves into the attention loader. The aim is to cut extra full-tensor read/write passes over PROJ/QB/KVR and two barriers, at the cost of more complex epilogues and register pressure.

```diff
diff --git a/kernel.hip b/kernel.hip
--- a/kernel.hip
+++ b/kernel.hip
@@ -18,11 +18,13 @@
 constexpr size_t WS_WUKV = 11 * MiB;
 constexpr size_t WS_WOUT = 12 * MiB;
 constexpr size_t WS_ROPE = 14 * MiB;
+constexpr size_t WS_GAINS = 15 * MiB;
 constexpr size_t WS_XN = 16 * MiB;
 constexpr size_t WS_MIXED = WS_XN;
 constexpr size_t WS_PROJ = 80 * MiB;
 constexpr size_t WS_QB = 320 * MiB;
-constexpr size_t WS_KVR = 368 * MiB;
+constexpr size_t WS_VB = 368 * MiB;
+constexpr size_t WS_SSQ = 400 * MiB;
 constexpr size_t WS_KB = 432 * MiB;
 constexpr size_t WS_MASK = 480 * MiB;
 constexpr size_t WS_END = 488 * MiB;
@@ -112,7 +114,8 @@
 template <class Epi, class Sched, bool ALIGN_EPI = false, bool SP2 = false>
 __device__ __forceinline__ void gemm_phase(PG8_LAS unsigned char* lds, const Gemm g, const Sched& S, const Epi& E) {
     const int tid = opaque_tid(), wid = __builtin_amdgcn_readfirstlane(tid >> 6), lane = tid & 63, wr = wid >> 2, wc = wid & 3, fr = lane & 15, fq = lane >> 4;
-    const int K = g.K, nt = K / BK, lda = g.lda;
+    int Kq = g.K, ldq = g.lda; asm volatile("" : "+s"(Kq), "+s"(ldq));
+    const int K = Kq, nt = K / BK, lda = ldq;
     unsigned voffA[2], voffB[2];
 #pragma unroll
     for (int i = 0; i < 2; ++i) { int R, C; stage_rc(tid * 16 + i * 8192, R, C); const int Rb = Epi::PERM ? ((R & ~31) + perm32(R & 31)) : R;
@@ -277,10 +280,24 @@
     if (n < 3816) return n - 3808 + 2624;
     return -1;
 }
-__device__ __forceinline__ void wtrans_tile(LAS float* t, const float* __restrict__ W, int K, int Nold, bf16* __restrict__ WT, int n0, int k0, bool remap, int tid) {
+__device__ __forceinline__ int win_phys2src(int n) {
+    const int tile = n >> 8, p = n & 255, bj = p >> 7, wcc = (p >> 5) & 3, i = p & 31;
+    const int pairdim = 16 * ((i >> 2) & 1) + 4 * (i >> 3) + (i & 3);
+    int logical = n;
+    if (tile < 4) logical = ((tile < 2) ? C_QA : C_KA) + 64 * (4 * (tile & 1) + wcc) + 32 * bj + i;
+    else if (tile == 8 || tile == 9) logical = C_QI + 64 * (4 * (tile - 8) + wcc) + (bj ? 32 + i : pairdim);
+    else if (tile == 14 && bj == 1 && wcc == 0) logical = C_KI + pairdim;
+    return win_src_col(logical);
+}
+__device__ __forceinline__ int wukv_phys2src(int n) {
+    const int t = n >> 8, p = n & 255, bj = p >> 7, wcc = (p >> 5) & 3, i = p & 31;
+    return 128 * (2 * t + (wcc >> 1)) + 64 * (wcc & 1) + 32 * bj + i;
+}
+__device__ __forceinline__ void wtrans_tile(LAS float* t, const float* __restrict__ W, int K, int Nold, bf16* __restrict__ WT, int n0, int k0, int mode, const float* __restrict__ gain, int tid) {
     __syncthreads();
-    for (int i = tid; i < 4096; i += 512) { const int kk = i >> 6, nn = i & 63; const int n = n0 + nn; const int src = remap ? win_src_col(n) : n;
-        t[kk * 65 + nn] = (src >= 0) ? W[(size_t)(k0 + kk) * Nold + src] : 0.f; }
+    for (int i = tid; i < 4096; i += 512) { const int kk = i >> 6, nn = i & 63; const int n = n0 + nn; const int src = (mode == 1) ? win_phys2src(n) : (mode == 2) ? wukv_phys2src(n) : n;
+        float v = (src >= 0) ? W[(size_t)(k0 + kk) * Nold + src] : 0.f; if (gain) v *= gain[k0 + kk];
+        t[kk * 65 + nn] = v; }
     __syncthreads();
     for (int i = tid; i < 4096; i += 512) { const int nn = i >> 6, kk = i & 63; WT[(size_t)(n0 + nn) * K + k0 + kk] = (bf16)f2bf(t[kk * 65 + nn]); }
 }
@@ -302,99 +319,151 @@
     for (int j = 0; j < 4; ++j) { const f32x4_t gg = gr[64 * j]; u32x2_t w; w.x = pk2(v[j].x * rs * gg.x, v[j].y * rs * gg.y); w.y = pk2(v[j].z * rs * gg.z, v[j].w * rs * gg.w); o[64 * j] = w; }
 }
 
-__device__ __forceinline__ void post_a_row(bf16* __restrict__ proj, const float* __restrict__ aq_g, const float* __restrict__ ak_g,
-                                           const float* __restrict__ cq_g, const float* __restrict__ ckv_g, const float* __restrict__ ropec, const float* __restrict__ ropes, int row, int lane) {
-    const int pos = row & (SEQ - 1);
-    bf16* p = proj + (size_t)row * NP;
-    const float* cs = ropec + pos * 32; const float* sn = ropes + pos * 32;
-    const int h = lane >> 3, j = lane & 7;
-#pragma unroll
-    for (int which = 0; which < 2; ++which) {
-        bf16* base = p + (which ? C_KA : C_QA) + 64 * h;
-        const float* g = which ? ak_g : aq_g;
-        const u32x2_t r1 = *(const u32x2_t*)(base + 4 * j), r2 = *(const u32x2_t*)(base + 32 + 4 * j);
-        float x1[4] = {bflo(r1.x), bfhi(r1.x), bflo(r1.y), bfhi(r1.y)}, x2[4] = {bflo(r2.x), bfhi(r2.x), bflo(r2.y), bfhi(r2.y)};
-        float ss = 0.f;
-#pragma unroll
-        for (int i = 0; i < 4; ++i) ss += x1[i] * x1[i] + x2[i] * x2[i];
-        ss += __shfl_xor(ss, 1); ss += __shfl_xor(ss, 2); ss += __shfl_xor(ss, 4);
-        const float rs = 1.0f / sqrtf(ss * (1.0f / 64.0f) + RMS_EPS);
-        const float sc = which ? 1.0f : C2A;
-        float o1[4], o2[4];
-#pragma unroll
-        for (int i = 0; i < 4; ++i) { const int d = 4 * j + i; const float a = x1[i] * rs * g[d], b = x2[i] * rs * g[d + 32]; const float c = cs[d], s = sn[d];
-            o1[i] = (a * c - b * s) * sc; o2[i] = (b * c + a * s) * sc; }
-        u32x2_t w1, w2; w1.x = pk2(o1[0], o1[1]); w1.y = pk2(o1[2], o1[3]); w2.x = pk2(o2[0], o2[1]); w2.y = pk2(o2[2], o2[3]);
-        *(u32x2_t*)(base + 4 * j) = w1; *(u32x2_t*)(base + 32 + 4 * j) = w2;
-    }
-    {
-        bf16* base = p + C_QI + 64 * h;
-        const unsigned r1 = *(const unsigned*)(base + 2 * j), r2 = *(const unsigned*)(base + 16 + 2 * j);
-        const float a0 = bflo(r1), a1 = bfhi(r1), b0 = bflo(r2), b1 = bfhi(r2);
-        const float c0 = cs[4 * j], s0 = sn[4 * j], c1 = cs[4 * j + 2], s1 = sn[4 * j + 2];
-        *(unsigned*)(base + 2 * j) = pk2(a0 * c0 - b0 * s0, a1 * c1 - b1 * s1);
-        *(unsigned*)(base + 16 + 2 * j) = pk2(b0 * c0 + a0 * s0, b1 * c1 + a1 * s1);
-    }
-    if (lane < 8) {
-        bf16* base = p + C_KI;
-        const unsigned r1 = *(const unsigned*)(base + 2 * j), r2 = *(const unsigned*)(base + 16 + 2 * j);
-        const float a0 = bflo(r1), a1 = bfhi(r1), b0 = bflo(r2), b1 = bfhi(r2);
-        const float c0 = cs[4 * j], s0 = sn[4 * j], c1 = cs[4 * j + 2], s1 = sn[4 * j + 2];
-        *(unsigned*)(base + 2 * j) = pk2(a0 * c0 - b0 * s0, a1 * c1 - b1 * s1);
-        *(unsigned*)(base + 16 + 2 * j) = pk2(b0 * c0 + a0 * s0, b1 * c1 + a1 * s1);
-    }
-    {
-        unsigned* base = (unsigned*)(p + C_CQ + 6 * lane);
-        const unsigned r0 = base[0], r1 = base[1], r2 = base[2];
-        float v[6] = {bflo(r0), bfhi(r0), bflo(r1), bfhi(r1), bflo(r2), bfhi(r2)};
-        float ss = 0.f;
-#pragma unroll
-        for (int i = 0; i < 6; ++i) ss += v[i] * v[i];
-        const float rs = 1.0f / sqrtf(wave_sum(ss) * (1.0f / 384.0f) + RMS_EPS);
-        const float* g = cq_g + 6 * lane;
-        base[0] = pk2(v[0] * rs * g[0], v[1] * rs * g[1]); base[1] = pk2(v[2] * rs * g[2], v[3] * rs * g[3]); base[2] = pk2(v[4] * rs * g[4], v[5] * rs * g[5]);
-    }
-    {
-        u32x2_t* base = (u32x2_t*)(p + C_CKV + 4 * lane);
-        const u32x2_t r = *base;
-        float v[4] = {bflo(r.x), bfhi(r.x), bflo(r.y), bfhi(r.y)};
-        float ss = (v[0] * v[0] + v[1] * v[1]) + (v[2] * v[2] + v[3] * v[3]);
-        const float rs = 1.0f / sqrtf(wave_sum(ss) * (1.0f / 256.0f) + RMS_EPS);
-        const float* g = ckv_g + 4 * lane;
-        u32x2_t w; w.x = pk2(v[0] * rs * g[0], v[1] * rs * g[1]); w.y = pk2(v[2] * rs * g[2], v[3] * rs * g[3]);
-        *base = w;
-    }
-}
-
-__device__ __forceinline__ void post_b_row(bf16* __restrict__ qb, const bf16* __restrict__ kvr, const bf16* __restrict__ proj, bf16* __restrict__ kb,
-                                           const float* __restrict__ bq_g, const float* __restrict__ bk_g, const float* __restrict__ ropec, const float* __restrict__ ropes, int row, int lane) {
-    const int pos = row & (SEQ - 1);
-    const float* cs = ropec + pos * 32; const float* sn = ropes + pos * 32;
-    const int h = lane >> 3, j = lane & 7;
-    const float c0 = cs[4 * j], s0 = sn[4 * j], c1 = cs[4 * j + 2], s1 = sn[4 * j + 2];
-#pragma unroll
-    for (int which = 0; which < 2; ++which) {
-        const bf16* nsrc = which ? (kvr + (size_t)row * 1024 + 128 * h + 8 * j) : (qb + (size_t)row * 768 + 96 * h + 8 * j);
-        const bf16* rsrc = which ? (proj + (size_t)row * NP + C_KR + 2 * j) : (qb + (size_t)row * 768 + 96 * h + 64 + 2 * j);
-        const float* g = which ? bk_g : bq_g;
-        const u32x4_t rn = *(const u32x4_t*)nsrc;
-        const unsigned r1 = *(const unsigned*)rsrc, r2 = *(const unsigned*)(rsrc + 16);
-        float v[8] = {bflo(rn.x), bfhi(rn.x), bflo(rn.y), bfhi(rn.y), bflo(rn.z), bfhi(rn.z), bflo(rn.w), bfhi(rn.w)};
-        const float a0 = bflo(r1), a1 = bfhi(r1), b0 = bflo(r2), b1 = bfhi(r2);
-        float ss = (a0 * a0 + a1 * a1) + (b0 * b0 + b1 * b1);
-#pragma unroll
-        for (int i = 0; i < 8; ++i) ss += v[i] * v[i];
-        ss += __shfl_xor(ss, 1); ss += __shfl_xor(ss, 2); ss += __shfl_xor(ss, 4);
-        const float rs = 1.0f / sqrtf(ss * (1.0f / 96.0f) + RMS_EPS);
-        const float sc = which ? 1.0f : C2B;
-        u32x4_t wn;
-        { const float* gn = g + 8 * j; const float q = rs * sc;
-          wn.x = pk2(v[0] * q * gn[0], v[1] * q * gn[1]); wn.y = pk2(v[2] * q * gn[2], v[3] * q * gn[3]); wn.z = pk2(v[4] * q * gn[4], v[5] * q * gn[5]); wn.w = pk2(v[6] * q * gn[6], v[7] * q * gn[7]); }
-        const float A0 = a0 * rs * g[64 + 2 * j], A1 = a1 * rs * g[64 + 2 * j + 1], B0 = b0 * rs * g[80 + 2 * j], B1 = b1 * rs * g[80 + 2 * j + 1];
-        const unsigned w1 = pk2((A0 * c0 - B0 * s0) * sc, (A1 * c1 - B1 * s1) * sc), w2 = pk2((B0 * c0 + A0 * s0) * sc, (B1 * c1 + A1 * s1) * sc);
-        bf16* dst = which ? (kb + (size_t)row * 768 + 96 * h) : (qb + (size_t)row * 768 + 96 * h);
-        *(u32x4_t*)(dst + 8 * j) = wn; *(unsigned*)(dst + 64 + 2 * j) = w1; *(unsigned*)(dst + 80 + 2 * j) = w2;
-    }
+
+namespace pg8 {
+__device__ __forceinline__ float silu_f(float g) { return g / (1.0f + __expf(-g)); }
+__device__ __forceinline__ float dot4(const f32x4 a) { return (a[0] * a[0] + a[1] * a[1]) + (a[2] * a[2] + a[3] * a[3]); }
+__device__ __forceinline__ u32x4 pack8(const f32x4 a, const f32x4 b) { u32x4 w; w.x = cvt_pk_bf16(a[0], a[1]); w.y = cvt_pk_bf16(a[2], a[3]); w.z = cvt_pk_bf16(b[0], b[1]); w.w = cvt_pk_bf16(b[2], b[3]); return w; }
+typedef unsigned u32x2 __attribute__((ext_vector_type(2)));
+__device__ __forceinline__ u32x2 pack4(const f32x4 a) { u32x2 w; w.x = cvt_pk_bf16(a[0], a[1]); w.y = cvt_pk_bf16(a[2], a[3]); return w; }
+
+struct EpiProj {
+    static constexpr bool PERM = true, AFTER_DRAIN = false;
+    bf16_t* P; float* ssq; const float* aq_g; const float* ak_g; const float* rc; const float* rs;
+    __device__ __forceinline__ void operator()(const f32x4 (&acc)[2][2][4][2], const Unit& u, int wr, int wc, int fr, int fq) const {
+        asm volatile("" : "+v"(fr), "+v"(fq));
+        const int tile = u.pn; const int row0 = u.pm * BM + wr * 64 + fr;
+        if (tile < 4) {
+            const bool isk = tile >= 2; const float* g = isk ? ak_g : aq_g; const float sc = isk ? 1.0f : C2A;
+            const int colbase = (isk ? C_KA : C_QA) + 64 * (4 * (tile & 1) + wc) + 8 * fq;
+            const f32x4 g1a = *(const f32x4*)(g + 8 * fq), g1b = *(const f32x4*)(g + 8 * fq + 4), g2a = *(const f32x4*)(g + 32 + 8 * fq), g2b = *(const f32x4*)(g + 36 + 8 * fq);
+#pragma unroll
+            for (int ai = 0; ai < 2; ++ai)
+#pragma unroll
+                for (int m = 0; m < 4; ++m) {
+                    const int row = row0 + ai * HALF + m * 16, pos = row & (SEQ - 1);
+                    const f32x4 x1a = acc[ai][0][m][0], x1b = acc[ai][0][m][1], x2a = acc[ai][1][m][0], x2b = acc[ai][1][m][1];
+                    float ss = (dot4(x1a) + dot4(x1b)) + (dot4(x2a) + dot4(x2b));
+                    ss += __shfl_xor(ss, 16); ss += __shfl_xor(ss, 32);
+                    const float rn = sc / sqrtf(ss * (1.0f / 64.0f) + RMS_EPS);
+                    const float* cp = rc + pos * 32 + 8 * fq; const float* sp = rs + pos * 32 + 8 * fq;
+                    const f32x4 ca = *(const f32x4*)cp, cb = *(const f32x4*)(cp + 4), sa = *(const f32x4*)sp, sb = *(const f32x4*)(sp + 4);
+                    const f32x4 a0 = x1a * rn * g1a, a1 = x1b * rn * g1b, b0 = x2a * rn * g2a, b1 = x2b * rn * g2b;
+                    bf16_t* dst = P + (size_t)row * NP + colbase;
+                    *(u32x4*)dst = pack8(a0 * ca - b0 * sa, a1 * cb - b1 * sb);
+                    *(u32x4*)(dst + 32) = pack8(b0 * ca + a0 * sa, b1 * cb + a1 * sb);
+                }
+        } else if (tile == 8 || tile == 9) {
+            const int colbase = C_QI + 64 * (4 * (tile - 8) + wc);
+#pragma unroll
+            for (int ai = 0; ai < 2; ++ai)
+#pragma unroll
+                for (int m = 0; m < 4; ++m) {
+                    const int row = row0 + ai * HALF + m * 16, pos = row & (SEQ - 1);
+                    const float* cp = rc + pos * 32 + 8 * fq; const float* sp = rs + pos * 32 + 8 * fq;
+                    const f32x4 c0 = *(const f32x4*)cp, c1 = *(const f32x4*)(cp + 4), s0 = *(const f32x4*)sp, s1 = *(const f32x4*)(sp + 4);
+                    const f32x4 c = (f32x4){c0[0], c0[2], c1[0], c1[2]}, s = (f32x4){s0[0], s0[2], s1[0], s1[2]};
+                    const f32x4 x1 = acc[ai][0][m][0], x2 = acc[ai][0][m][1];
+                    bf16_t* dst = P + (size_t)row * NP + colbase;
+                    *(u32x2*)(dst + 4 * fq) = pack4(x1 * c - x2 * s);
+                    *(u32x2*)(dst + 16 + 4 * fq) = pack4(x2 * c + x1 * s);
+                    *(u32x4*)(dst + 32 + 8 * fq) = pack8(acc[ai][1][m][0], acc[ai][1][m][1]);
+                }
+        } else if (tile == 14) {
+#pragma unroll
+            for (int ai = 0; ai < 2; ++ai)
+#pragma unroll
+                for (int m = 0; m < 4; ++m) {
+                    const int row = row0 + ai * HALF + m * 16, pos = row & (SEQ - 1);
+                    bf16_t* dst = P + (size_t)row * NP + tile * BM;
+                    float ss = dot4(acc[ai][0][m][0]) + dot4(acc[ai][0][m][1]);
+                    ss += __shfl_xor(ss, 16); ss += __shfl_xor(ss, 32);
+                    if (fq == 0) ssq[(size_t)row * 24 + 16 + wc] = ss;
+                    *(u32x4*)(dst + 32 * wc + 8 * fq) = pack8(acc[ai][0][m][0], acc[ai][0][m][1]);
+                    if (wc == 0) {
+                        const float* cp = rc + pos * 32 + 8 * fq; const float* sp = rs + pos * 32 + 8 * fq;
+                        const f32x4 c0 = *(const f32x4*)cp, c1 = *(const f32x4*)(cp + 4), s0 = *(const f32x4*)sp, s1 = *(const f32x4*)(sp + 4);
+                        const f32x4 c = (f32x4){c0[0], c0[2], c1[0], c1[2]}, s = (f32x4){s0[0], s0[2], s1[0], s1[2]};
+                        const f32x4 x1 = acc[ai][1][m][0], x2 = acc[ai][1][m][1];
+                        *(u32x2*)(dst + HALF + 4 * fq) = pack4(x1 * c - x2 * s);
+                        *(u32x2*)(dst + HALF + 16 + 4 * fq) = pack4(x2 * c + x1 * s);
+                    } else {
+                        *(u32x4*)(dst + HALF + 32 * wc + 8 * fq) = pack8(acc[ai][1][m][0], acc[ai][1][m][1]);
+                    }
+                }
+        } else {
+            const bool gate = (tile == 6 || tile == 7 || tile == 10 || tile == 11), lat = (tile >= 12);
+#pragma unroll
+            for (int ai = 0; ai < 2; ++ai)
+#pragma unroll
+                for (int m = 0; m < 4; ++m) {
+                    const int row = row0 + ai * HALF + m * 16;
+                    bf16_t* dst = P + (size_t)row * NP + tile * BM + 32 * wc + 8 * fq;
+#pragma unroll
+                    for (int bj = 0; bj < 2; ++bj) {
+                        f32x4 v0 = acc[ai][bj][m][0], v1 = acc[ai][bj][m][1];
+                        if (lat) { float ss = dot4(v0) + dot4(v1); ss += __shfl_xor(ss, 16); ss += __shfl_xor(ss, 32);
+                            if (fq == 0) ssq[(size_t)row * 24 + (tile == 12 ? 4 * bj : 8 + 4 * bj) + wc] = ss; }
+                        if (gate) { v0 = (f32x4){silu_f(v0[0]), silu_f(v0[1]), silu_f(v0[2]), silu_f(v0[3])}; v1 = (f32x4){silu_f(v1[0]), silu_f(v1[1]), silu_f(v1[2]), silu_f(v1[3])}; }
+                        *(u32x4*)(dst + bj * HALF) = pack8(v0, v1);
+                    }
+                }
+        }
+    }
+};
+
+struct EpiKV {
+    static constexpr bool PERM = true, AFTER_DRAIN = false;
+    bf16_t* KB; bf16_t* VB; const bf16_t* P; const float* ssq; const float* bk_g; const float* rc; const float* rs;
+    __device__ __forceinline__ float row_rkv(int row) const {
+        const f32x4 q0 = *(const f32x4*)(ssq + (size_t)row * 24 + 12), q1 = *(const f32x4*)(ssq + (size_t)row * 24 + 16);
+        return 1.0f / sqrtf((((q0[0] + q0[1]) + (q0[2] + q0[3])) + ((q1[0] + q1[1]) + (q1[2] + q1[3]))) * (1.0f / 256.0f) + RMS_EPS);
+    }
+    __device__ __forceinline__ void operator()(const f32x4 (&acc)[2][2][4][2], const Unit& u, int wr, int wc, int fr, int fq) const {
+        asm volatile("" : "+v"(fr), "+v"(fq));
+        const int head = 2 * u.pn + (wc >> 1); const int row0 = u.pm * BM + wr * 64 + fr;
+        if (wc & 1) {
+#pragma unroll
+            for (int ai = 0; ai < 2; ++ai)
+#pragma unroll
+                for (int m = 0; m < 4; ++m) {
+                    const int row = row0 + ai * HALF + m * 16;
+                    const float rkv = row_rkv(row);
+                    bf16_t* dst = VB + (size_t)row * 512 + 64 * head + 8 * fq;
+#pragma unroll
+                    for (int bj = 0; bj < 2; ++bj) *(u32x4*)(dst + 32 * bj) = pack8(acc[ai][bj][m][0] * rkv, acc[ai][bj][m][1] * rkv);
+                    asm volatile("" ::: "memory");
+                }
+        } else {
+#pragma unroll
+            for (int ai = 0; ai < 2; ++ai)
+#pragma unroll
+                for (int m = 0; m < 4; ++m) {
+                    const int row = row0 + ai * HALF + m * 16, pos = row & (SEQ - 1);
+                    const float rkv = row_rkv(row);
+                    const u32x2 k1 = *(const u32x2*)(P + (size_t)row * NP + C_KR + 4 * fq), k2 = *(const u32x2*)(P + (size_t)row * NP + C_KR + 16 + 4 * fq);
+                    const f32x4 x1 = (f32x4){bflo(k1.x), bfhi(k1.x), bflo(k1.y), bfhi(k1.y)}, x2 = (f32x4){bflo(k2.x), bfhi(k2.x), bflo(k2.y), bfhi(k2.y)};
+                    float ssn = (dot4(acc[ai][0][m][0]) + dot4(acc[ai][0][m][1])) + (dot4(acc[ai][1][m][0]) + dot4(acc[ai][1][m][1]));
+                    float ssr = dot4(x1) + dot4(x2);
+                    ssn += __shfl_xor(ssn, 16); ssn += __shfl_xor(ssn, 32); ssr += __shfl_xor(ssr, 16); ssr += __shfl_xor(ssr, 32);
+                    const float rk = 1.0f / sqrtf((ssn * rkv * rkv + ssr) * (1.0f / 96.0f) + RMS_EPS);
+                    bf16_t* dst = KB + (size_t)row * 768 + 96 * head;
+                    const float sn = rkv * rk;
+#pragma unroll
+                    for (int bj = 0; bj < 2; ++bj) { const f32x4 g0 = *(const f32x4*)(bk_g + 32 * bj + 8 * fq), g1 = *(const f32x4*)(bk_g + 32 * bj + 8 * fq + 4);
+                        *(u32x4*)(dst + 32 * bj + 8 * fq) = pack8(acc[ai][bj][m][0] * sn * g0, acc[ai][bj][m][1] * sn * g1); }
+                    const f32x4 gr1 = *(const f32x4*)(bk_g + 64 + 4 * fq), gr2 = *(const f32x4*)(bk_g + 80 + 4 * fq);
+                    const float* cp = rc + pos * 32 + 8 * fq; const float* sp = rs + pos * 32 + 8 * fq;
+                    const f32x4 c0 = *(const f32x4*)cp, c1 = *(const f32x4*)(cp + 4), s0 = *(const f32x4*)sp, s1 = *(const f32x4*)(sp + 4);
+                    const f32x4 c = (f32x4){c0[0], c0[2], c1[0], c1[2]}, s = (f32x4){s0[0], s0[2], s1[0], s1[2]};
+                    const f32x4 a = x1 * rk * gr1, b = x2 * rk * gr2;
+                    *(u32x2*)(dst + 64 + 4 * fq) = pack4(a * c - b * s);
+                    *(u32x2*)(dst + 80 + 4 * fq) = pack4(b * c + a * s);
+                    asm volatile("" ::: "memory");
+                }
+        }
+    }
+};
 }
 
 constexpr int IDX_QPITCH = 1040;
@@ -503,104 +572,8 @@
     }
 }
 
-struct AttnArgs { const bf16* Q; const bf16* K; const bf16* V; const bf16* G; bf16* O; const unsigned long long* mask; int qpitch, qhs, kpitch, khs, vpitch, vhs, gpitch, ocol; };
-
-template <int DQK> struct AttnCfg { static constexpr int KP = (DQK + 8) * 2, VP = 192, K_OFF = 0, V_OFF = 64 * KP, WS_OFF = V_OFF + 64 * VP, LDS = WS_OFF + 8 * 64 * 4; };
-
-template <int DQK, bool MASKED>
-__device__ __forceinline__ void attn_unit8(LAS unsigned char* lds, const AttnArgs& a, int b, int h, int q0) {
-    typedef AttnCfg<DQK> C;
-    const int tid = opaque_tid(), lane = tid & 63, w = __builtin_amdgcn_readfirstlane(tid >> 6), r32 = lane & 31, hi = lane >> 5;
-    const size_t rowb = (size_t)b * SEQ;
-    const int qw = q0 + 32 * w, ntw = (qw >> 6) + 1, nt = (q0 >> 6) + 4;
-    constexpr int NS = DQK / 16;
-    bf16x8_t qf[NS];
-    { const bf16* qp = a.Q + (rowb + qw + r32) * a.qpitch + h * a.qhs + 8 * hi;
-#pragma unroll
-      for (int s = 0; s < NS; ++s) qf[s] = *(const bf16x8_t*)(qp + 16 * s); }
-    f32x16_t o0, o1;
-#pragma unroll
-    for (int r = 0; r < 16; ++r) { o0[r] = 0.f; o1[r] = 0.f; }
-    float m = -INFINITY, l = 0.f;
-    LAS float* wsf = (LAS float*)(lds + C::WS_OFF) + w * 64;
-    const bf16* Kh = a.K + rowb * a.kpitch + h * a.khs; const bf16* Vh = a.V + rowb * a.vpitch + h * a.vhs;
-    const unsigned long long* mrow = MASKED ? a.mask + ((size_t)(b * 64 + (qw >> 5)) * 64) * 16 : nullptr;
-    const LAS unsigned char* kfrag = lds + C::K_OFF + r32 * C::KP + hi * 16;
-    const LAS unsigned char* vfrag = lds + C::V_OFF + (4 * hi + ((lane & 15) >> 2)) * C::VP + (16 * ((lane >> 4) & 1) + 4 * (lane & 3)) * 2;
-    for (int t = 0; t < nt; ++t) {
-        __syncthreads();
-        constexpr int KCH = DQK / 8;
-        for (int c = tid; c < 64 * KCH; c += 512) { const int r = c / KCH, ch = c % KCH;
-            *(LAS u32x4_t*)(lds + C::K_OFF + r * C::KP + ch * 16) = *(const u32x4_t*)(Kh + (size_t)(64 * t + r) * a.kpitch + ch * 8); }
-        for (int c = tid; c < 64 * 8; c += 512) { const int r = c >> 3, ch = c & 7;
-            *(LAS u32x4_t*)(lds + C::V_OFF + r * C::VP + ch * 16) = *(const u32x4_t*)(Vh + (size_t)(64 * t + r) * a.vpitch + ch * 8); }
-        __syncthreads();
-        if (t < ntw) {
-            f32x16_t p0, p1;
-#pragma unroll
-            for (int r = 0; r < 16; ++r) { p0[r] = 0.f; p1[r] = 0.f; }
-#pragma unroll
-            for (int s = 0; s < NS; ++s) {
-                const bf16x8_t k0 = *(const LAS bf16x8_t*)(kfrag + s * 32), k1 = *(const LAS bf16x8_t*)(kfrag + 32 * C::KP + s * 32);
-                p0 = __builtin_amdgcn_mfma_f32_32x32x16_bf16(k0, qf[s], p0, 0, 0, 0);
-                p1 = __builtin_amdgcn_mfma_f32_32x32x16_bf16(k1, qf[s], p1, 0, 0, 0);
-            }
-            if (MASKED) {
-                const unsigned long long* mw = mrow + (size_t)(2 * t) * 16;
-#pragma unroll
-                for (int r = 0; r < 16; ++r) { const unsigned long long w0 = mw[r], w1 = mw[16 + r];
-                    if (!((w0 >> lane) & 1ull)) p0[r] = -INFINITY;
-                    if (!((w1 >> lane) & 1ull)) p1[r] = -INFINITY; }
-            }
-            float mx = fmaxf(p0[0], p1[0]);
-#pragma unroll
-            for (int r = 1; r < 16; ++r) mx = fmaxf(mx, fmaxf(p0[r], p1[r]));
-            mx = fmaxf(mx, __shfl_xor(mx, 32));
-            const float mnew = fmaxf(m, mx), muse = (mnew == -INFINITY) ? 0.f : mnew;
-            const float alpha = __builtin_amdgcn_exp2f(m - muse);
-            float rs = 0.f;
-#pragma unroll
-            for (int r = 0; r < 16; ++r) { p0[r] = __builtin_amdgcn_exp2f(p0[r] - muse); p1[r] = __builtin_amdgcn_exp2f(p1[r] - muse); rs += p0[r] + p1[r]; }
-            rs += __shfl_xor(rs, 32);
-            l = l * alpha + rs; m = mnew;
-            if (hi == 0) wsf[r32] = alpha;
-            asm volatile("s_waitcnt lgkmcnt(0)" ::: "memory");
-#pragma unroll
-            for (int r = 0; r < 16; ++r) { const float f = wsf[crow(r, hi)]; o0[r] *= f; o1[r] *= f; }
-            bf16x8_t pa[4];
-#pragma unroll
-            for (int k = 0; k < 4; ++k) { u32x4_t pw;
-#pragma unroll
-                for (int i = 0; i < 4; ++i) { const float lo = (k < 2) ? p0[8 * (k & 1) + 2 * i] : p1[8 * (k & 1) + 2 * i], hh = (k < 2) ? p0[8 * (k & 1) + 2 * i + 1] : p1[8 * (k & 1) + 2 * i + 1]; pw[i] = pk2(lo, hh); }
-                pa[k] = __builtin_bit_cast(bf16x8_t, pw); }
-#pragma unroll
-            for (int k = 0; k < 4; ++k) {
-#pragma unroll
-                for (int db = 0; db < 2; ++db) {
-                    const LAS unsigned char* vp = vfrag + (16 * k) * C::VP + db * 64;
-                    const s16x4_t lo = __builtin_bit_cast(s16x4_t, __builtin_amdgcn_ds_read_tr16_b64_v4i16((LAS s16x4_t*)vp));
-                    const s16x4_t hh = __builtin_bit_cast(s16x4_t, __builtin_amdgcn_ds_read_tr16_b64_v4i16((LAS s16x4_t*)(vp + 8 * C::VP)));
-                    const bf16x8_t vb = (bf16x8_t){lo[0], lo[1], lo[2], lo[3], hh[0], hh[1], hh[2], hh[3]};
-                    if (db == 0) o0 = __builtin_amdgcn_mfma_f32_32x32x16_bf16(pa[k], vb, o0, 0, 0, 0);
-                    else o1 = __builtin_amdgcn_mfma_f32_32x32x16_bf16(pa[k], vb, o1, 0, 0, 0);
-                }
-            }
-        }
-    }
-    asm volatile("s_waitcnt lgkmcnt(0)" ::: "memory");
-    if (hi == 0) wsf[32 + r32] = l;
-    asm volatile("s_waitcnt lgkmcnt(0)" ::: "memory");
-#pragma unroll
-    for (int r = 0; r < 16; ++r) {
-        const int row = qw + crow(r, hi);
-        const float inv = 1.0f / wsf[32 + crow(r, hi)];
-        const bf16* gp = a.G + (rowb + row) * a.gpitch + 64 * h;
-        bf16* op = a.O + (rowb + row) * 1024 + a.ocol + 64 * h;
-        const float g0 = bf2f(gp[r32]), g1 = bf2f(gp[32 + r32]);
-        const float s0 = g0 / (1.0f + __expf(-g0)), s1 = g1 / (1.0f + __expf(-g1));
-        op[r32] = (bf16)f2bf(o0[r] * inv * s0); op[32 + r32] = (bf16)f2bf(o1[r] * inv * s1);
-    }
-}
+struct AttnArgs { const bf16* Q; const bf16* K; const bf16* V; const bf16* G; bf16* O; const unsigned long long* mask; const float* ssq; const float* qg; const float* rc; const float* rs;
+                  int qpitch, qhs, kpitch, khs, vpitch, vhs, gpitch, ocol; };
 namespace fa {
 using bf16x8=__attribute__((ext_vector_type(8)))short;
 using s16x4=__attribute__((ext_vector_type(4)))short;
@@ -673,7 +646,7 @@
 #ifndef ATTN_STORE16
 #define ATTN_STORE16(p,v) (*(u32x4*)(p)=(v))
 #endif
-template<int THRL,bool SEL,int NS> __device__ __forceinline__ void attn_unit(int b,int h,int qb,const AttnArgs&a,char*shm){
+template<int THRL,bool SEL,int NS,bool QN> __device__ __forceinline__ void attn_unit(int b,int h,int qb,const AttnArgs&a,char*shm){
   const int tid=opaque_tid(),lane=tid&63,r32=lane&31,hi=lane>>5; const int wid=__builtin_amdgcn_readfirstlane(tid>>6);
   const long rowbase=(long)b*SEQ; const int q0=qb*QB;
   const long qpitch=a.qpitch,kpitch=a.kpitch,vpitch=a.vpitch;
@@ -700,6 +673,34 @@
   bf16x8 qr[NS];
   #pragma unroll
   for(int d0=0;d0<NS;++d0)qr[d0]=*reinterpret_cast<const bf16x8*>(&Qw[(long)r32*qpitch+d0*16+hi*8]);
+  if constexpr(QN){
+    static_assert(NS==6,"QN is the 96-dim head group");
+    const long row=rowbase+q0+wid*QBLK+r32; const int pos=q0+wid*QBLK+r32;
+    float qv[6][8]; float ss=0.f;
+    #pragma unroll
+    for(int d0=0;d0<6;++d0){
+      #pragma unroll
+      for(int j=0;j<8;++j){ qv[d0][j]=bf2f((unsigned short)qr[d0][j]); ss+=qv[d0][j]*qv[d0][j]; } }
+    ss+=__shfl_xor(ss,32);
+    const float*sq=a.ssq+row*24; float msq=0.f;
+    #pragma unroll
+    for(int i=0;i<12;++i)msq+=sq[i];
+    msq=msq*(1.0f/384.0f)+1e-6f;
+    const float rn=C2B/sqrtf(ss*(1.0f/96.0f)+1e-6f*msq);
+    const float*gq=a.qg+8*hi;
+    #pragma unroll
+    for(int d0=0;d0<4;++d0){
+      #pragma unroll
+      for(int j=0;j<8;++j)qv[d0][j]*=rn*gq[16*d0+j]; }
+    const float*cp=a.rc+pos*32+16*hi,*sp=a.rs+pos*32+16*hi;
+    #pragma unroll
+    for(int j=0;j<8;++j){ const float x1=qv[4][j]*rn*gq[64+j],x2=qv[5][j]*rn*gq[80+j],c=cp[2*j],s=sp[2*j]; qv[4][j]=x1*c-x2*s; qv[5][j]=x2*c+x1*s; }
+    #pragma unroll
+    for(int d0=0;d0<6;++d0){ u32x4 w;
+      #pragma unroll
+      for(int e=0;e<4;++e)w[e]=pk2(qv[d0][2*e],qv[d0][2*e+1]);
+      qr[d0]=__builtin_bit_cast(bf16x8,w); }
+  }
   float l_reg=0.f;f32x16 o[2];o[0]=f32x16{};o[1]=f32x16{};
   const int qrel=wid*QBLK+r32;
   #define CMASK(P0,P1,t) do{int jb_=(t)-(NT-4); if(jb_>(wid>>1))allneg(P0,P1);}while(0)
@@ -808,7 +809,7 @@
     for(int i=0;i<4;++i){const int row=i*8+(lane>>3),ch=lane&7; const u32x4 v=*(const u32x4*)(stg+row*64+ch*8);
       const u32x4 g=*(const u32x4*)(Gw+(long)row*a.gpitch+ch*8); u32x4 w;
       #pragma unroll
-      for(int e=0;e<4;++e){ const float g0=bflo(g[e]),g1=bfhi(g[e]); const float s0=g0/(1.0f+__expf(-g0)),s1=g1/(1.0f+__expf(-g1)); w[e]=pk2(bflo(v[e])*s0,bfhi(v[e])*s1); }
+      for(int e=0;e<4;++e) w[e]=pk2(bflo(v[e])*bflo(g[e]),bfhi(v[e])*bfhi(g[e]));
       ATTN_STORE16(Ow+(long)row*1024+ch*8,w);} }
   asm volatile("s_waitcnt lgkmcnt(0)\n\ts_barrier":::"memory");
   #undef DMA_K
@@ -907,18 +908,11 @@
 __global__ void __launch_bounds__(NWAVES * 64, 2) mega_fwd(MegaArgs args) {
     extern __shared__ __attribute__((aligned(16))) unsigned char lds_raw[];
     LAS unsigned char* lds = (LAS unsigned char*)lds_raw;
-    int tid = opaque_tid(), lane = tid & 63; const int wave = __builtin_amdgcn_readfirstlane(tid >> 6);
+    const int tid = opaque_tid(), lane = tid & 63; const int wave = __builtin_amdgcn_readfirstlane(tid >> 6);
     const int G = gridDim.x, bx = blockIdx.x, vcu = (G % 8 == 0) ? (bx % 8) * (G / 8) + bx / 8 : bx;
-    unsigned char* ws = args.ws;
-    const float* x = args.in[0]; const float* norm_gain = args.in[1]; const float* w_in = args.in[2];
-    const float* a_q_norm = args.in[3]; const float* a_k_norm = args.in[4]; const float* b_q_lat = args.in[5]; const float* b_kv_lat = args.in[6];
-    const float* w_uq = args.in[7]; const float* w_ukv = args.in[8]; const float* b_q_norm = args.in[9]; const float* b_k_norm = args.in[10];
-    const float* w_out = args.in[11];
-    bf16* WIN = (bf16*)(ws + WS_WIN); bf16* WUQ = (bf16*)(ws + WS_WUQ); bf16* WUKV = (bf16*)(ws + WS_WUKV); bf16* WOUT = (bf16*)(ws + WS_WOUT);
-    float* RC = (float*)(ws + WS_ROPE); float* RS = RC + SEQ * 32;
-    bf16* XN = (bf16*)(ws + WS_XN); bf16* MIXED = (bf16*)(ws + WS_MIXED); bf16* PROJ = (bf16*)(ws + WS_PROJ);
-    bf16* QB = (bf16*)(ws + WS_QB); bf16* KVR = (bf16*)(ws + WS_KVR); bf16* KB = (bf16*)(ws + WS_KB);
-    unsigned long long* MASK = (unsigned long long*)(ws + WS_MASK);
+    unsigned char* const ws = args.ws;
+#define WSP(T, off) ((T*)(ws + (off)))
+    float* const GAINS = WSP(float, WS_GAINS);
 
     for (int u = tid; u < (LDS_BYTES - LDSCTL_OFF) / 4; u += NWAVES * 64) ((LAS unsigned*)(lds + LDSCTL_OFF))[u] = 0u;
     __syncthreads();
@@ -926,69 +920,64 @@
 
     const int gw = vcu * NWAVES + wave, NGW = G * NWAVES;
 
-    for (int i = vcu * 512 + tid; i < SEQ * 32; i += G * 512) rope_table_elem(RC, RS, i);
     {
+        float* RC = WSP(float, WS_ROPE); float* RS = RC + SEQ * 32;
+        for (int i = vcu * 512 + tid; i < SEQ * 32; i += G * 512) rope_table_elem(RC, RS, i);
+        if (vcu == 0 && tid < 320) { const int i = tid; GAINS[i] = (i < 64) ? args.in[3][i] : (i < 128) ? args.in[4][i - 64] : (i < 224) ? args.in[9][i - 128] : args.in[10][i - 224]; }
         constexpr int T_IN = (NP / 64) * 16, T_UQ = 12 * 6, T_UKV = 16 * 4, T_OUT = 16 * 16;
         LAS float* tile = (LAS float*)lds;
         for (int it = vcu; it < T_IN + T_UQ + T_UKV + T_OUT; it += G) {
             int r = it;
-            if (r < T_IN) { wtrans_tile(tile, w_in, 1024, D_IN_OLD, WIN, (r % (NP / 64)) * 64, (r / (NP / 64)) * 64, true, tid); continue; } r -= T_IN;
-            if (r < T_UQ) { wtrans_tile(tile, w_uq, 384, 768, WUQ, (r % 12) * 64, (r / 12) * 64, false, tid); continue; } r -= T_UQ;
-            if (r < T_UKV) { wtrans_tile(tile, w_ukv, 256, 1024, WUKV, (r % 16) * 64, (r / 16) * 64, false, tid); continue; } r -= T_UKV;
-            wtrans_tile(tile, w_out, 1024, 1024, WOUT, (r % 16) * 64, (r / 16) * 64, false, tid);
+            if (r < T_IN) { wtrans_tile(tile, args.in[2], 1024, D_IN_OLD, WSP(bf16, WS_WIN), (r % (NP / 64)) * 64, (r / (NP / 64)) * 64, 1, nullptr, tid); continue; } r -= T_IN;
+            if (r < T_UQ) { wtrans_tile(tile, args.in[7], 384, 768, WSP(bf16, WS_WUQ), (r % 12) * 64, (r / 12) * 64, 0, args.in[5], tid); continue; } r -= T_UQ;
+            if (r < T_UKV) { wtrans_tile(tile, args.in[8], 256, 1024, WSP(bf16, WS_WUKV), (r % 16) * 64, (r / 16) * 64, 2, args.in[6], tid); continue; } r -= T_UKV;
+            wtrans_tile(tile, args.in[11], 1024, 1024, WSP(bf16, WS_WOUT), (r % 16) * 64, (r / 16) * 64, 0, nullptr, tid);
         }
-    }
-    for (int m = gw; m < MTOK; m += NGW) rmsnorm_x_row(x, norm_gain, XN, m, lane);
+        for (int m = gw; m < MTOK; m += NGW) rmsnorm_x_row(args.in[0], args.in[1], WSP(bf16, WS_XN), m, lane);
+    }
     xcd_barrier(bar);
 
     {
-        pg8::Gemm g{XN, WIN, MTOK, NP, 1024, 1024}; pg8::StaticOrder S; S.init(MTOK, NP, G, bx);
-        pg8::EpiBf16<0> E{PROJ, NP, nullptr, 0, 0, 1.f};
+        pg8::Gemm g{WSP(bf16, WS_XN), WSP(bf16, WS_WIN), MTOK, NP, 1024, 1024}; pg8::StaticOrder S; S.init(MTOK, NP, G, bx);
+        pg8::EpiProj E{WSP(bf16, WS_PROJ), WSP(float, WS_SSQ), GAINS, GAINS + 64, WSP(float, WS_ROPE), WSP(float, WS_ROPE) + SEQ * 32};
+        pg8::gemm_phase<pg8::EpiProj, pg8::StaticOrder, true, true>(lds, g, S, E);
+    }
+    xcd_barrier(bar);
+
+    {
+        pg8::Gemm g{WSP(bf16, WS_PROJ) + C_CQ, WSP(bf16, WS_WUQ), MTOK, 768, 384, NP}; pg8::StaticOrder S; S.init(MTOK, 768, G, bx);
+        pg8::EpiBf16<0> E{WSP(bf16, WS_QB), 768, nullptr, 0, 0, 1.f};
         pg8::gemm_phase<pg8::EpiBf16<0>, pg8::StaticOrder, true, true>(lds, g, S, E);
     }
-    xcd_barrier(bar);
-
-    tid = opaque_tid(); lane = tid & 63;
-    for (int m = gw; m < MTOK; m += NGW) post_a_row(PROJ, a_q_norm, a_k_norm, b_q_lat, b_kv_lat, RC, RS, m, lane);
-    xcd_barrier(bar);
-
     {
-        pg8::Gemm g{PROJ + C_CQ, WUQ, MTOK, 768, 384, NP}; pg8::StaticOrder S; S.init(MTOK, 768, G, bx);
-        pg8::EpiBf16<0> E{QB, 768, nullptr, 0, 0, 1.f};
-        pg8::gemm_phase<pg8::EpiBf16<0>, pg8::StaticOrder, true, true>(lds, g, S, E);
-    }
-    {
-        pg8::Gemm g{PROJ + C_CKV, WUKV, MTOK, 1024, 256, NP}; pg8::StaticOrder S; S.init(MTOK, 1024, G, bx);
-        pg8::EpiBf16<0> E{KVR, 1024, nullptr, 0, 0, 1.f};
-        pg8::gemm_phase<pg8::EpiBf16<0>, pg8::StaticOrder, true, true>(lds, g, S, E);
+        pg8::Gemm g{WSP(bf16, WS_PROJ) + C_CKV, WSP(bf16, WS_WUKV), MTOK, 1024, 256, NP}; pg8::StaticOrder S; S.init(MTOK, 1024, G, bx);
+        pg8::EpiKV E{WSP(bf16, WS_KB), WSP(bf16, WS_VB), WSP(bf16, WS_PROJ), WSP(float, WS_SSQ), GAINS + 224, WSP(float, WS_ROPE), WSP(float, WS_ROPE) + SEQ * 32};
+        pg8::gemm_phase<pg8::EpiKV, pg8::StaticOrder, true, true>(lds, g, S, E);
     }
     for (int p = vcu; p < 512; p += G) {
         const int b = p & 15, qq = p >> 4;
-        indexer_unit(lds, PROJ, MASK, b, 63 - qq);
-        indexer_unit(lds, PROJ, MASK, b, qq);
+        indexer_unit(lds, WSP(bf16, WS_PROJ), WSP(unsigned long long, WS_MASK), b, 63 - qq);
+        indexer_unit(lds, WSP(bf16, WS_PROJ), WSP(unsigned long long, WS_MASK), b, qq);
     }
     xcd_barrier(bar);
 
-    tid = opaque_tid(); lane = tid & 63;
-    for (int m = gw; m < MTOK; m += NGW) post_b_row(QB, KVR, PROJ, KB, b_q_norm, b_k_norm, RC, RS, m, lane);
-    xcd_barrier(bar);
-
     {
-        const AttnArgs aA{PROJ + C_QA, PROJ + C_KA, PROJ + C_VA, PROJ + C_GA, MIXED, MASK, NP, 64, NP, 64, NP, 64, NP, 0};
-        const AttnArgs aB{QB, KB, KVR + 64, PROJ + C_GB, MIXED, nullptr, 768, 96, 768, 96, 1024, 128, NP, 512};
+        bf16* PROJ = WSP(bf16, WS_PROJ); bf16* MIXED = WSP(bf16, WS_MIXED);
+        const AttnArgs aA{PROJ + C_QA, PROJ + C_KA, PROJ + C_VA, PROJ + C_GA, MIXED, WSP(unsigned long long, WS_MASK), nullptr, nullptr, nullptr, nullptr, NP, 64, NP, 64, NP, 64, NP, 0};
+        const AttnArgs aB{WSP(bf16, WS_QB), WSP(bf16, WS_KB), WSP(bf16, WS_VB), PROJ + C_GB, MIXED, nullptr, WSP(float, WS_SSQ), GAINS + 128, WSP(float, WS_ROPE), WSP(float, WS_ROPE) + SEQ * 32, 768, 96, 768, 96, 512, 64, NP, 512};
         for (int p = vcu; p < 512; p += G) {
             const int s = p & 3, h = (p >> 2) & 7, b = p >> 5;
-            fa::attn_unit<8, true, 4>(b, h, 7 - s, aA, (char*)lds_raw);
-            fa::attn_unit<8, true, 4>(b, h, s, aA, (char*)lds_raw);
-            fa::attn_unit<8, false, 6>(b, h, 7 - s, aB, (char*)lds_raw);
-            fa::attn_unit<8, false, 6>(b, h, s, aB, (char*)lds_raw);
+            fa::attn_unit<8, true, 4, false>(b, h, 7 - s, aA, (char*)lds_raw);
+            fa::attn_unit<8, true, 4, false>(b, h, s, aA, (char*)lds_raw);
+            fa::attn_unit<8, false, 6, true>(b, h, 7 - s, aB, (char*)lds_raw);
+            fa::attn_unit<8, false, 6, true>(b, h, s, aB, (char*)lds_raw);
         }
     }
     xcd_barrier(bar);
 
     {
-        pg8::Gemm g{MIXED, WOUT, MTOK, 1024, 1024, 1024}; pg8::StaticOrder S; S.init(MTOK, 1024, G, bx);
-        pg8::EpiResF32 E{x, args.out, 1024};
+        pg8::Gemm g{WSP(bf16, WS_MIXED), WSP(bf16, WS_WOUT), MTOK, 1024, 1024, 1024}; pg8::StaticOrder S; S.init(MTOK, 1024, G, bx);
+        pg8::EpiResF32 E{args.in[0], args.out, 1024};
         pg8::gemm_phase<pg8::EpiResF32, pg8::StaticOrder, true, true>(lds, g, S, E);
     }
 }
```

New measurement: 1.041 ms. -6.4%, faster.
